# Performance work log

Measured on AMD Instinct MI355X. Metric: run time of the kernel, lower is better.

Reference implementation:

```python
"""Hybrid parallel-branch backbone block for a flow-matching generator over latent tokens.

Inputs:  x (BATCH, SEQ, D_MODEL) noisy latent tokens (flattened GRID_W-wide grid),
         c (BATCH, D_MODEL) conditioning vector, ctx (BATCH, CTX_LEN, D_MODEL) context tokens,
         c_ctx (D_MODEL,) learned modulation vector for context tokens, plus per-layer weights
         stacked along a leading DEPTH axis.
Output:  (BATCH, SEQ, D_MODEL) latent stream after DEPTH layers and a final RMSNorm.

Each layer: adaLN-modulated RMSNorm -> one combined input projection partitioned among four
parallel mixers (bidirectional chunkwise retention, bidirectional S5 diagonal SSM + GLU,
short gated convolution, chunked gMLP spatial gating) -> per-branch projection to D_MODEL ->
per-channel sigmoid-gated merge -> one output projection -> gated residual; then
adaLN-modulated RMSNorm -> SwiGLU FFN -> gated residual. Context tokens use the same weights,
are modulated by c_ctx and read only context; latent tokens read context + latent.
"""
import math
import jax, jax.numpy as jnp
from jax import lax
import numpy as np

D_MODEL = 2048
BATCH = 1
SEQ = 8192
DEPTH = 4

GRID_W = 64
CTX_LEN = 256
BRANCH_W = 512
N_BRANCH = 4
N_SECTIONS = 10
RET_HEADS = 4
RET_DK = BRANCH_W // RET_HEADS
RET_CHUNK = 128
ROPE_BASE = 10000.0
S5_GROUP = 16
S5_GROUPS = BRANCH_W // S5_GROUP
S5_STATE = 64
CONV_W = 3
CMLP_CHUNK = 128
CMLP_GROUPS = 4
CMLP_GW = BRANCH_W // CMLP_GROUPS
D_FF = ((8 * D_MODEL + 3 * 256 - 1) // (3 * 256)) * 256
EPS = 1e-6


F32 = jnp.float32


def rms_norm(x, g):
    xf = x.astype(F32)
    y = xf * lax.rsqrt(jnp.mean(xf * xf, axis=-1, keepdims=True) + EPS)
    return (y * g.astype(F32)).astype(x.dtype)


def layer_norm(x, g, b):
    xf = x.astype(F32)
    mu = jnp.mean(xf, axis=-1, keepdims=True)
    var = jnp.mean(jnp.square(xf - mu), axis=-1, keepdims=True)
    return ((xf - mu) * lax.rsqrt(var + EPS) * g.astype(F32) + b.astype(F32)).astype(x.dtype)


def modulate(x, g, shift, scale):
    return rms_norm(x, g) * (1 + scale) + shift


def swiglu(h, w1, w3, w2):
    return (jax.nn.silu(h @ w1) * (h @ w3)) @ w2


def rope_tables(rows):
    row = jnp.broadcast_to(jnp.arange(rows)[:, None], (rows, GRID_W)).reshape(-1).astype(F32)
    col = jnp.broadcast_to(jnp.arange(GRID_W)[None, :], (rows, GRID_W)).reshape(-1).astype(F32)
    nf = RET_DK // 4
    freqs = ROPE_BASE ** (-jnp.arange(nf, dtype=F32) / nf)
    ang = jnp.concatenate([row[:, None] * freqs, col[:, None] * freqs], axis=-1)
    return jnp.cos(ang), jnp.sin(ang)


def rope(t, cos, sin):
    t1, t2 = t[..., :RET_DK // 2], t[..., RET_DK // 2:]
    return jnp.concatenate([t1 * cos - t2 * sin, t1 * sin + t2 * cos], axis=-1)


def retention_scan(q, k, v, log_gamma, s0, include_diag):
    '''One direction of chunkwise retention. q (or None), k, v: (B,H,N,d) f32;
    log_gamma (H,); s0 (B,H,d,d). Returns (outputs or None, final state).'''
    b, h, n, d = k.shape
    nc = n // RET_CHUNK
    pos = jnp.arange(RET_CHUNK, dtype=F32)
    lg = log_gamma[:, None]
    kc = k.reshape(b, h, nc, RET_CHUNK, d)
    vc = v.reshape(b, h, nc, RET_CHUNK, d)
    k_decay = jnp.exp(lg * (RET_CHUNK - 1 - pos))
    chunk_kv = jnp.einsum('bhncd,bhnce->bhnde', kc * k_decay[None, :, None, :, None], vc)
    g_chunk = jnp.exp(log_gamma * RET_CHUNK)[None, :, None, None]

    def step(s, u):
        return g_chunk * s + u, s

    s_final, s_start = lax.scan(step, s0, jnp.moveaxis(chunk_kv, 2, 0))
    if q is None:
        return None, s_final
    s_start = jnp.moveaxis(s_start, 0, 2)
    qc = q.reshape(b, h, nc, RET_CHUNK, d)
    q_decay = jnp.exp(lg * (pos + 1.0))
    cross = jnp.einsum('bhncd,bhnde->bhnce', qc * q_decay[None, :, None, :, None], s_start)
    diff = pos[:, None] - pos[None, :]
    mask = diff >= 0 if include_diag else diff > 0
    dmat = jnp.where(mask, jnp.exp(lg[:, :, None] * jnp.maximum(diff, 0.0)), 0.0)
    scores = jnp.einsum('bhnid,bhnjd->bhnij', qc, kc) * dmat[None, :, None]
    intra = jnp.einsum('bhnij,bhnje->bhnie', scores, vc)
    return (intra + cross).reshape(b, h, n, d), s_final


def _heads(t):
    if t is None:
        return None
    b, n, _ = t.shape
    return t.reshape(b, n, RET_HEADS, RET_DK).transpose(0, 2, 1, 3).astype(F32)


def _flip(t):
    return None if t is None else t[:, :, ::-1]


def _retention_out(o, g):
    mu = jnp.mean(o, axis=-1, keepdims=True)
    var = jnp.mean(jnp.square(o - mu), axis=-1, keepdims=True)
    o = (o - mu) * lax.rsqrt(var + EPS)
    b, h, n, d = o.shape
    o = o.transpose(0, 2, 1, 3).reshape(b, n, h * d)
    return (o * jax.nn.silu(g.astype(F32))).astype(g.dtype)


def retention_mixer(q, k, v, g, qc, kc, vc, gc, decay_logit, cos, sin):
    lg = jax.nn.log_sigmoid(decay_logit.astype(F32))
    scale = RET_DK ** -0.5
    q = rope(_heads(q), cos, sin) * scale
    k = rope(_heads(k), cos, sin)
    v = _heads(v)
    qc = None if qc is None else _heads(qc) * scale
    kc, vc = _heads(kc), _heads(vc)
    s0 = jnp.zeros((k.shape[0], RET_HEADS, RET_DK, RET_DK), F32)
    oc_f, sc_f = retention_scan(qc, kc, vc, lg[0], s0, True)
    oc_b, sc_b = retention_scan(_flip(qc), _flip(kc), _flip(vc), lg[1], s0, False)
    ox_f, _ = retention_scan(q, k, v, lg[0], sc_f, True)
    ox_b, _ = retention_scan(_flip(q), _flip(k), _flip(v), lg[1], sc_b, False)
    y = _retention_out(ox_f + _flip(ox_b), g)
    yc = None if qc is None else _retention_out(oc_f + _flip(oc_b), gc)
    return y, yc


def s5_discretize(a_re, a_im, b_re, b_im, log_dt):
    dt = jnp.exp(log_dt)[:, None]
    mag = jnp.exp(dt * a_re)
    ang = dt * a_im
    ab_re, ab_im = mag * jnp.cos(ang), mag * jnp.sin(ang)
    nr, ni = ab_re - 1.0, ab_im
    den = a_re * a_re + a_im * a_im
    f_re = (nr * a_re + ni * a_im) / den
    f_im = (ni * a_re - nr * a_im) / den
    bb_re = f_re[..., None] * b_re - f_im[..., None] * b_im
    bb_im = f_re[..., None] * b_im + f_im[..., None] * b_re
    return ab_re, ab_im, bb_re, bb_im


def s5_scan(ug, ab_re, ab_im, bb_re, bb_im, s0_re, s0_im):
    '''ug (B,N,G,16) f32; returns states (B,N,G,P) real / imag parts.'''
    bu_re = jnp.einsum('bngc,gpc->bngp', ug, bb_re)
    bu_im = jnp.einsum('bngc,gpc->bngp', ug, bb_im)
    bu_re = bu_re.at[:, 0].add(ab_re * s0_re - ab_im * s0_im)
    bu_im = bu_im.at[:, 0].add(ab_re * s0_im + ab_im * s0_re)
    a_re = jnp.broadcast_to(ab_re, bu_re.shape)
    a_im = jnp.broadcast_to(ab_im, bu_im.shape)

    def combine(e1, e2):
        a1r, a1i, b1r, b1i = e1
        a2r, a2i, b2r, b2i = e2
        return (a2r * a1r - a2i * a1i, a2r * a1i + a2i * a1r,
                a2r * b1r - a2i * b1i + b2r, a2r * b1i + a2i * b1r + b2i)

    _, _, x_re, x_im = lax.associative_scan(combine, (a_re, a_im, bu_re, bu_im), axis=1)
    return x_re, x_im


def s5_readout(x_re, x_im, ug, c_re, c_im, d, w_glu):
    b, n = ug.shape[:2]
    y = (jnp.einsum('bngp,gcp->bngc', x_re, c_re.astype(F32))
         - jnp.einsum('bngp,gcp->bngc', x_im, c_im.astype(F32))
         + d.astype(F32).reshape(S5_GROUPS, S5_GROUP) * ug)
    y = jax.nn.gelu(y.reshape(b, n, BRANCH_W))
    return y * jax.nn.sigmoid(y @ w_glu.astype(F32))


def s5_mixer(u, uc, a_re, a_im, b_re, b_im, c_re, c_im, d, log_dt, w_glu, need_ctx):
    b, n, _ = u.shape
    ug = u.astype(F32).reshape(b, n, S5_GROUPS, S5_GROUP)
    ucg = uc.astype(F32).reshape(b, uc.shape[1], S5_GROUPS, S5_GROUP)
    a_re, a_im = a_re.astype(F32), a_im.astype(F32)
    disc = [s5_discretize(a_re, a_im, b_re[i].astype(F32), b_im[i].astype(F32),
                          log_dt[i].astype(F32)) for i in range(2)]
    s0 = jnp.zeros((b, S5_GROUPS, S5_STATE), F32)
    cf_re, cf_im = s5_scan(ucg, *disc[0], s0, s0)
    cb_re, cb_im = s5_scan(ucg[:, ::-1], *disc[1], s0, s0)
    xf_re, xf_im = s5_scan(ug, *disc[0], cf_re[:, -1], cf_im[:, -1])
    xb_re, xb_im = s5_scan(ug[:, ::-1], *disc[1], cb_re[:, -1], cb_im[:, -1])
    y = s5_readout(xf_re + xb_re[:, ::-1], xf_im + xb_im[:, ::-1], ug,
                   c_re, c_im, d, w_glu).astype(u.dtype)
    if not need_ctx:
        return y, None
    yc = s5_readout(cf_re + cb_re[:, ::-1], cf_im + cb_im[:, ::-1], ucg,
                    c_re, c_im, d, w_glu).astype(uc.dtype)
    return y, yc


def conv_mixer(xin, bg, cg, conv_w):
    z = cg * xin
    y = lax.conv_general_dilated(z, conv_w[:, None, :], window_strides=(1,),
                                 padding=((CONV_W // 2, CONV_W // 2),),
                                 dimension_numbers=('NWC', 'WIO', 'NWC'),
                                 feature_group_count=BRANCH_W)
    return bg * y


def chunk_mlp_mixer(gu, gv, ln_g, ln_b, w_s, b_s):
    u = jax.nn.gelu(gu)
    v = layer_norm(jax.nn.gelu(gv), ln_g, ln_b)
    b, n, _ = v.shape
    vg = v.reshape(b, n // CMLP_CHUNK, CMLP_CHUNK, CMLP_GROUPS, CMLP_GW)
    mixed = jnp.einsum('bnpgc,gqp->bnqgc', vg, w_s) + b_s.T[None, None, :, :, None]
    return u * mixed.reshape(b, n, BRANCH_W)


def merge_branches(h, outs, w_branch, w_merge, b_merge, w_out):
    o = jnp.stack(outs, axis=2)
    ybr = jnp.einsum('bnke,ked->bnkd', o, w_branch)
    b, n, _ = h.shape
    gates = jax.nn.sigmoid(h @ w_merge + b_merge).reshape(b, n, N_BRANCH, D_MODEL)
    return jnp.sum(gates * ybr, axis=2) @ w_out


def mixing_sublayer(h, hc, cos, sin, need_ctx, w_in, ret_decay_logit, s5_a_re, s5_a_im,
                    s5_b_re, s5_b_im, s5_c_re, s5_c_im, s5_d, s5_log_dt, s5_w_glu, conv_w,
                    cmlp_ln_g, cmlp_ln_b, cmlp_ws, cmlp_bs, w_branch, w_merge, b_merge, w_out):
    q, k, v, g, u, cx, cb, cc, gu, gv = jnp.split(h @ w_in, N_SECTIONS, axis=-1)
    if need_ctx:
        qc, kc, vc, gc, uc, cxc, cbc, ccc, guc, gvc = jnp.split(hc @ w_in, N_SECTIONS, axis=-1)
    else:
        qc = gc = None
        kc, vc = jnp.split(hc @ w_in[:, 1 * BRANCH_W:3 * BRANCH_W], 2, axis=-1)
        uc = hc @ w_in[:, 4 * BRANCH_W:5 * BRANCH_W]
    y_ret, yc_ret = retention_mixer(q, k, v, g, qc, kc, vc, gc, ret_decay_logit, cos, sin)
    y_s5, yc_s5 = s5_mixer(u, uc, s5_a_re, s5_a_im, s5_b_re, s5_b_im, s5_c_re, s5_c_im,
                           s5_d, s5_log_dt, s5_w_glu, need_ctx)
    y = merge_branches(h, [y_ret, y_s5, conv_mixer(cx, cb, cc, conv_w),
                           chunk_mlp_mixer(gu, gv, cmlp_ln_g, cmlp_ln_b, cmlp_ws, cmlp_bs)],
                       w_branch, w_merge, b_merge, w_out)
    if not need_ctx:
        return y, None
    yc = merge_branches(hc, [yc_ret, yc_s5, conv_mixer(cxc, cbc, ccc, conv_w),
                             chunk_mlp_mixer(guc, gvc, cmlp_ln_g, cmlp_ln_b, cmlp_ws, cmlp_bs)],
                        w_branch, w_merge, b_merge, w_out)
    return y, yc


def setup_inputs(seed: int = 0) -> dict:
    key = jax.random.key(seed)
    ks = jax.random.split(key, 32)
    L, D, BW, F = DEPTH, D_MODEL, BRANCH_W, D_FF
    G, P, GC = S5_GROUPS, S5_STATE, S5_GROUP

    def nrm(i, shape, scale):
        return jax.random.normal(ks[i], shape, F32) * scale

    hh = np.arange(RET_HEADS, dtype=np.float32)
    gamma0 = 1.0 - 2.0 ** (-5.0 - hh)
    logit0 = jnp.asarray(np.log(gamma0 / (1.0 - gamma0)), F32)
    return {
        'x': nrm(0, (BATCH, SEQ, D), 1.0),
        'c': nrm(1, (BATCH, D), 1.0),
        'ctx': nrm(2, (BATCH, CTX_LEN, D), 1.0),
        'c_ctx': nrm(3, (D,), 1.0),
        'ada_w': nrm(4, (L, D, 6 * D), 0.5 * D ** -0.5),
        'ada_b': nrm(5, (L, 6 * D), 0.02),
        'norm1_g': 1.0 + nrm(6, (L, D), 0.02),
        'norm2_g': 1.0 + nrm(7, (L, D), 0.02),
        'w_in': nrm(8, (L, D, N_SECTIONS * BW), D ** -0.5),
        'ret_decay_logit': logit0 + nrm(9, (L, 2, RET_HEADS), 0.05),
        's5_a_re': -0.5 + nrm(10, (L, G, P), 0.01),
        's5_a_im': jnp.pi * jnp.arange(P, dtype=F32) + nrm(11, (L, G, P), 0.01),
        's5_b_re': nrm(12, (L, 2, G, P, GC), (2.0 * GC) ** -0.5),
        's5_b_im': nrm(13, (L, 2, G, P, GC), (2.0 * GC) ** -0.5),
        's5_c_re': nrm(14, (L, G, GC, P), (2.0 * P) ** -0.5),
        's5_c_im': nrm(15, (L, G, GC, P), (2.0 * P) ** -0.5),
        's5_d': nrm(16, (L, BW), 1.0),
        's5_log_dt': jax.random.uniform(ks[17], (L, 2, G), F32,
                                        minval=math.log(1e-3), maxval=math.log(1e-1)),
        's5_w_glu': nrm(18, (L, BW, BW), BW ** -0.5),
        'conv_w': nrm(19, (L, CONV_W, BW), CONV_W ** -0.5),
        'cmlp_ln_g': 1.0 + nrm(20, (L, BW), 0.02),
        'cmlp_ln_b': nrm(21, (L, BW), 0.02),
        'cmlp_ws': nrm(22, (L, CMLP_GROUPS, CMLP_CHUNK, CMLP_CHUNK), CMLP_CHUNK ** -0.5),
        'cmlp_bs': 1.0 + nrm(23, (L, CMLP_GROUPS, CMLP_CHUNK), 0.1),
        'w_branch': nrm(24, (L, N_BRANCH, BW, D), BW ** -0.5),
        'w_merge': nrm(25, (L, D, N_BRANCH * D), D ** -0.5),
        'b_merge': nrm(26, (L, N_BRANCH * D), 0.02),
        'w_out': nrm(27, (L, D, D), D ** -0.5),
        'ffn_w1': nrm(28, (L, D, F), D ** -0.5),
        'ffn_w3': nrm(29, (L, D, F), D ** -0.5),
        'ffn_w2': nrm(30, (L, F, D), F ** -0.5),
        'final_norm_g': 1.0 + nrm(31, (D,), 0.02),
    }


def reference(x, c, ctx, c_ctx, ada_w, ada_b, norm1_g, norm2_g, w_in, ret_decay_logit,
              s5_a_re, s5_a_im, s5_b_re, s5_b_im, s5_c_re, s5_c_im, s5_d, s5_log_dt,
              s5_w_glu, conv_w, cmlp_ln_g, cmlp_ln_b, cmlp_ws, cmlp_bs, w_branch, w_merge,
              b_merge, w_out, ffn_w1, ffn_w3, ffn_w2, final_norm_g):
    rows = x.shape[1] // GRID_W
    cos, sin = rope_tables(rows)
    silu_c = jax.nn.silu(c)
    silu_cc = jax.nn.silu(c_ctx)
    xc = ctx
    for l in range(DEPTH):
        need_ctx = l < DEPTH - 1
        mod = silu_c @ ada_w[l] + ada_b[l]
        modc = silu_cc @ ada_w[l] + ada_b[l]
        sh1, sc1, g1, sh2, sc2, g2 = [m[:, None, :] for m in jnp.split(mod, 6, axis=-1)]
        sh1c, sc1c, g1c, sh2c, sc2c, g2c = jnp.split(modc, 6, axis=-1)
        h = modulate(x, norm1_g[l], sh1, sc1)
        hc = modulate(xc, norm1_g[l], sh1c, sc1c)
        y, yc = mixing_sublayer(h, hc, cos, sin, need_ctx, w_in[l], ret_decay_logit[l],
                                s5_a_re[l], s5_a_im[l], s5_b_re[l], s5_b_im[l], s5_c_re[l],
                                s5_c_im[l], s5_d[l], s5_log_dt[l], s5_w_glu[l], conv_w[l],
                                cmlp_ln_g[l], cmlp_ln_b[l], cmlp_ws[l], cmlp_bs[l],
                                w_branch[l], w_merge[l], b_merge[l], w_out[l])
        x = x + g1 * y
        x = x + g2 * swiglu(modulate(x, norm2_g[l], sh2, sc2), ffn_w1[l], ffn_w3[l], ffn_w2[l])
        if need_ctx:
            xc = xc + g1c * yc
            xc = xc + g2c * swiglu(modulate(xc, norm2_g[l], sh2c, sc2c),
                                   ffn_w1[l], ffn_w3[l], ffn_w2[l])
    return rms_norm(x, final_norm_g)
```

## Files before the change

kernel.hip:

```cpp
#include <hip/hip_runtime.h>
#include <cstdio>
#include <cstdint>
#define LAS __attribute__((address_space(3)))
namespace pg8 {
#define PG8_LAS __attribute__((address_space(3)))
typedef unsigned short bf16_t;
typedef short bf16x8 __attribute__((ext_vector_type(8)));
typedef float f32x4 __attribute__((ext_vector_type(4)));
typedef unsigned u32x4 __attribute__((ext_vector_type(4)));
constexpr int BM = 256, BK = 64, HALF = 128, HTB = HALF * BK * 2  , STAGE_BYTES = 8 * HTB, NXCD = 8, WGM = 3;

__host__ __device__ __forceinline__ int lds_byte(int r, int c) { const int st = (r >> 4) * 2 + (c >> 5), rr = r & 15, cc = c & 31, ob = rr * 64 + cc * 2; return st * 1024 + (ob ^ (((ob >> 9) & 1) << 5)); }
__host__ __device__ __forceinline__ void stage_rc(int b, int& R, int& C) { const int st = b / 1024, sb = b % 1024, swz = sb ^ (((sb >> 9) & 1) << 5); R = (st >> 1) * 16 + swz / 64; C = (st & 1) * 32 + (swz % 64) / 2; }
__host__ __device__ __forceinline__ int perm32(int rho) { const int n = rho >> 4, i = rho & 15; return 8 * (i >> 2) + 4 * n + (i & 3); }

struct Unit { int pm, pn, k0, nt; };
struct Gemm { const bf16_t* A; const bf16_t* Bt; int M, N, K; };

struct StaticOrder {
    int nM, nN, nwg, G, c, nt;
    __host__ __device__ void init(int M, int N, int K, int G_, int c_) { nM = M / BM; nN = N / BM; nwg = nM * nN; G = G_; c = c_; nt = K / BK; }
    __host__ __device__ bool next(int i, Unit& u) const {
        const long L = (long)i * G + c; if (L >= nwg) return false;
        int wgid = (int)L; { const int q = nwg / NXCD, r = nwg % NXCD, xcd = wgid % NXCD, off = wgid / NXCD; wgid = (xcd < r ? xcd * (q + 1) : r * (q + 1) + (xcd - r) * q) + off; }
        const int nig = WGM * nN, gid = wgid / nig, fm = gid * WGM, gsz = (nM - fm) < WGM ? (nM - fm) : WGM;
        u.pm = fm + ((wgid % nig) % gsz); u.pn = (wgid % nig) / gsz; u.k0 = 0; u.nt = nt; return true;
    }
    __device__ __forceinline__ void a_ready(const Unit&) const {}
    __device__ __forceinline__ void done(const Unit&) const {}
};

typedef float f32x2_cv __attribute__((ext_vector_type(2))); typedef __bf16 bf16x2_cv __attribute__((ext_vector_type(2)));
__device__ __forceinline__ unsigned cvt_pk_bf16(float lo, float hi) { f32x2_cv v = {lo, hi}; bf16x2_cv b = __builtin_convertvector(v, bf16x2_cv); return __builtin_bit_cast(unsigned, b); }
typedef float f32x2 __attribute__((ext_vector_type(2)));
template <class Epi, class Sched, bool ALIGN_EPI = false, bool SP2 = false>
__device__ __forceinline__ void gemm_phase(PG8_LAS unsigned char* lds, const Gemm g, const Sched& S, const Epi& E, const int tid_in) {
    int tid_l = tid_in; asm volatile("" : "+v"(tid_l));
    const int tid = tid_l, wid = __builtin_amdgcn_readfirstlane(tid >> 6), lane = tid & 63, wr = wid >> 2, wc = wid & 3, fr = lane & 15, fq = lane >> 4;
    const int K = g.K;
    unsigned voffA[2], voffB[2];
#pragma unroll
    for (int i = 0; i < 2; ++i) { int R, C; stage_rc(tid * 16 + i * 8192, R, C); const int Rb = Epi::PERM ? ((R & ~31) + perm32(R & 31)) : R;
        voffA[i] = (unsigned)(R * K + C) * 2u; voffB[i] = (unsigned)(Rb * K + C) * 2u; }
    const size_t kstep = (size_t)(BK * 2);
    const size_t hstep = (size_t)HALF * K * 2;
    const size_t tstep = 2 * hstep;
    const unsigned ldsw = (unsigned)wid * 1024u;
    const int aoff = lds_byte(wr * 64 + fr, fq * 8), boff = lds_byte(wc * 32 + fr, fq * 8);
#define PG8_SA(b, h) (((b) * 2 + (h)) * HTB)
#define PG8_SB(b, h) ((4 + (b) * 2 + (h)) * HTB)
#define PG8_STAGE(bufoff, gbase, voff) do { _Pragma("unroll") for (int _i = 0; _i < 2; ++_i) \
        __builtin_amdgcn_global_load_lds((const unsigned*)((const char*)(gbase) + (voff)[_i]), (PG8_LAS unsigned*)(lds + (bufoff) + ldsw + _i * 8192), 16, 0, 0); } while (0)
#define PG8_LDA(dst, b, h) do { _Pragma("unroll") for (int m = 0; m < 4; ++m) _Pragma("unroll") for (int k = 0; k < 2; ++k) dst[m][k] = *(const PG8_LAS bf16x8*)(lds + PG8_SA(b, h) + aoff + m * 2048 + k * 1024); } while (0)
#define PG8_LDB(dst, b, h) do { _Pragma("unroll") for (int n = 0; n < 2; ++n) _Pragma("unroll") for (int k = 0; k < 2; ++k) dst[n][k] = *(const PG8_LAS bf16x8*)(lds + PG8_SB(b, h) + boff + n * 2048 + k * 1024); } while (0)
#define PG8_MMA(ai, bj, At, Bt) do { __builtin_amdgcn_s_setprio(1); _Pragma("unroll") for (int m = 0; m < 4; ++m) _Pragma("unroll") for (int n = 0; n < 2; ++n) _Pragma("unroll") for (int k = 0; k < 2; ++k) \
        acc[ai][bj][m][n] = __builtin_amdgcn_mfma_f32_16x16x32_bf16(Bt[n][k], At[m][k], acc[ai][bj][m][n], 0, 0, 0); __builtin_amdgcn_s_setprio(0); } while (0)
#define PG8_WAIT_V(n) asm volatile("s_waitcnt vmcnt(" #n ")" ::: "memory")
#define PG8_WAIT_L(n) asm volatile("s_waitcnt lgkmcnt(" #n ")" ::: "memory")
#define PG8_BAR __builtin_amdgcn_s_barrier()
#define PG8_SCHED __builtin_amdgcn_sched_barrier(0)
    Unit cur, nxt; int ui = 0;
    if (!S.next(0, cur)) return;
    f32x4 acc[2][2][4][2];
#pragma unroll
    for (int a = 0; a < 2; ++a)
#pragma unroll
        for (int b = 0; b < 2; ++b)
#pragma unroll
            for (int m = 0; m < 4; ++m)
#pragma unroll
                for (int n = 0; n < 2; ++n) acc[a][b][m][n] = (f32x4){0.f, 0.f, 0.f, 0.f};
    bf16x8 At[4][2], B0[2][2], B1[2][2];
    const char* cA = (const char*)g.A + (size_t)cur.pm * tstep + (size_t)cur.k0 * 2; const char* cB = (const char*)g.Bt + (size_t)cur.pn * tstep + (size_t)cur.k0 * 2;
    S.a_ready(cur);
    if constexpr (SP2) {
        PG8_STAGE(PG8_SB(0, 0), cB, voffB); PG8_STAGE(PG8_SB(0, 1), cB + hstep, voffB); PG8_STAGE(PG8_SA(0, 0), cA, voffA); PG8_STAGE(PG8_SA(0, 1), cA + hstep, voffA);
        if (wr == 1) PG8_BAR;
        PG8_WAIT_V(2); PG8_BAR;
        PG8_STAGE(PG8_SB(1, 0), cB + kstep, voffB); PG8_STAGE(PG8_SA(1, 0), cA + kstep, voffA); PG8_STAGE(PG8_SB(1, 1), cB + hstep + kstep, voffB);
        PG8_WAIT_V(6); PG8_BAR;
    } else {
        PG8_STAGE(PG8_SB(0, 0), cB, voffB); PG8_STAGE(PG8_SA(0, 0), cA, voffA); PG8_STAGE(PG8_SB(0, 1), cB + hstep, voffB); PG8_STAGE(PG8_SA(0, 1), cA + hstep, voffA);
        if (wr == 1) PG8_BAR;
        PG8_WAIT_V(4); PG8_BAR;
        PG8_STAGE(PG8_SB(1, 0), cB + kstep, voffB); PG8_STAGE(PG8_SA(1, 0), cA + kstep, voffA); PG8_STAGE(PG8_SB(1, 1), cB + hstep + kstep, voffB);
        PG8_WAIT_V(6); PG8_BAR;
    }
    for (;;) {
        const bool has_next = S.next(ui + 1, nxt);
        const char* nA = has_next ? (const char*)g.A + (size_t)nxt.pm * tstep + (size_t)nxt.k0 * 2 : cA; const char* nB = has_next ? (const char*)g.Bt + (size_t)nxt.pn * tstep + (size_t)nxt.k0 * 2 : cB;
        const int nt = cur.nt;
        for (int t = 0; t < nt; t += 2) {
            const bool last = (t == nt - 2);
            const char* a1 = cA + (size_t)(t + 1) * kstep;
            const char* a2 = last ? nA : cA + (size_t)(t + 2) * kstep; const char* b2 = last ? nB : cB + (size_t)(t + 2) * kstep;
            const char* a3 = a2 + kstep; const char* b3 = b2 + kstep;
            if (last && has_next) S.a_ready(nxt);
            if constexpr (SP2) {
            PG8_LDB(B0, 0, 0); PG8_LDB(B1, 0, 1); PG8_SCHED; PG8_LDA(At, 0, 0); PG8_STAGE(PG8_SA(1, 1), a1 + hstep, voffA);
            PG8_WAIT_V(8); PG8_WAIT_L(0); PG8_BAR; PG8_MMA(0, 0, At, B0); PG8_MMA(0, 1, At, B1); PG8_BAR; PG8_SCHED;
            PG8_LDA(At, 0, 1); PG8_STAGE(PG8_SB(0, 0), b2, voffB); PG8_STAGE(PG8_SB(0, 1), b2 + hstep, voffB); PG8_STAGE(PG8_SA(0, 0), a2, voffA);
            PG8_WAIT_V(8); PG8_WAIT_L(0); PG8_BAR; PG8_MMA(1, 0, At, B0); PG8_MMA(1, 1, At, B1); PG8_BAR; PG8_SCHED;
            PG8_LDB(B0, 1, 0); PG8_LDB(B1, 1, 1); PG8_SCHED; PG8_LDA(At, 1, 0); PG8_STAGE(PG8_SA(0, 1), a2 + hstep, voffA);
            PG8_WAIT_V(8); PG8_WAIT_L(0); PG8_BAR; PG8_MMA(0, 0, At, B0); PG8_MMA(0, 1, At, B1); PG8_BAR; PG8_SCHED;
            PG8_LDA(At, 1, 1); PG8_STAGE(PG8_SB(1, 0), b3, voffB); PG8_STAGE(PG8_SB(1, 1), b3 + hstep, voffB); PG8_STAGE(PG8_SA(1, 0), a3, voffA);
            PG8_WAIT_V(8); PG8_WAIT_L(0); PG8_BAR; PG8_MMA(1, 0, At, B0); PG8_MMA(1, 1, At, B1); PG8_BAR; PG8_SCHED;
            } else {
            PG8_LDB(B0, 0, 0); PG8_SCHED; PG8_LDA(At, 0, 0); PG8_STAGE(PG8_SA(1, 1), a1 + hstep, voffA);
            PG8_WAIT_L(8); PG8_BAR; PG8_WAIT_L(0); PG8_MMA(0, 0, At, B0); PG8_BAR; PG8_SCHED;
            PG8_LDB(B1, 0, 1); PG8_STAGE(PG8_SB(0, 0), b2, voffB);
            PG8_BAR; PG8_WAIT_L(0); PG8_MMA(0, 1, At, B1); PG8_BAR;
            PG8_LDA(At, 0, 1); PG8_STAGE(PG8_SA(0, 0), a2, voffA);
            PG8_BAR; PG8_WAIT_L(0); PG8_MMA(1, 0, At, B0); PG8_BAR; PG8_SCHED;
            PG8_STAGE(PG8_SB(0, 1), b2 + hstep, voffB);
            PG8_WAIT_V(6); PG8_BAR; PG8_MMA(1, 1, At, B1); PG8_BAR;
            PG8_LDB(B0, 1, 0); PG8_SCHED; PG8_LDA(At, 1, 0); PG8_STAGE(PG8_SA(0, 1), a2 + hstep, voffA);
            PG8_WAIT_L(8); PG8_BAR; PG8_WAIT_L(0); PG8_MMA(0, 0, At, B0); PG8_BAR; PG8_SCHED;
            PG8_LDB(B1, 1, 1); PG8_STAGE(PG8_SB(1, 0), b3, voffB);
            PG8_BAR; PG8_WAIT_L(0); PG8_MMA(0, 1, At, B1); PG8_BAR;
            PG8_LDA(At, 1, 1); PG8_STAGE(PG8_SA(1, 0), a3, voffA);
            PG8_BAR; PG8_WAIT_L(0); PG8_MMA(1, 0, At, B0); PG8_BAR; PG8_SCHED;
            PG8_STAGE(PG8_SB(1, 1), b3 + hstep, voffB);
            PG8_WAIT_V(6); PG8_BAR; PG8_MMA(1, 1, At, B1); PG8_BAR;
            }
        }
        if constexpr (ALIGN_EPI) { if (wr == 0) PG8_BAR; }
        if constexpr (!Epi::AFTER_DRAIN) { E(acc, cur, wr, wc, fr, fq); S.done(cur); }
        if (!has_next) break;
#pragma unroll
        for (int a = 0; a < 2; ++a)
#pragma unroll
            for (int b = 0; b < 2; ++b)
#pragma unroll
                for (int m = 0; m < 4; ++m)
#pragma unroll
                    for (int n = 0; n < 2; ++n) acc[a][b][m][n] = (f32x4){0.f, 0.f, 0.f, 0.f};
        cur = nxt; cA = nA; cB = nB; ++ui;
        if constexpr (ALIGN_EPI) { if (wr == 1) PG8_BAR; }
    }
    PG8_WAIT_V(0);
    if constexpr (!ALIGN_EPI) { if (wr == 0) PG8_BAR; }
    PG8_BAR;
    if constexpr (Epi::AFTER_DRAIN) { E.fused(acc, cur, wr, wc, fr, fq, lds, wid, lane); S.done(cur); }
#undef PG8_SA
#undef PG8_SB
#undef PG8_STAGE
#undef PG8_LDA
#undef PG8_LDB
#undef PG8_MMA
#undef PG8_WAIT_V
#undef PG8_WAIT_L
#undef PG8_BAR
#undef PG8_SCHED
}
}
#define XB_TMO      128
#define XB_XCNT(j)  (256  + 64 * (j))
#define XB_XSUB(j)  (1280 + 64 * (j))
#define XB_XGEN(j)  (2304 + 64 * (j))
#define XB_TOP      3328
#define XB_TOPGEN   3392
#define XCD_BAR_WORDS 3456
#define XB_SPIN_CAP (1u << 18)

__device__ __forceinline__ unsigned xb_ld(unsigned* p)              { return __hip_atomic_load(p, __ATOMIC_RELAXED, __HIP_MEMORY_SCOPE_AGENT); }
__device__ __forceinline__ unsigned xb_add(unsigned* p, unsigned v) { return __hip_atomic_fetch_add(p, v, __ATOMIC_RELAXED, __HIP_MEMORY_SCOPE_AGENT); }
__device__ __forceinline__ unsigned xb_xcc_id() { return (unsigned)__builtin_amdgcn_s_getreg((3 << 11) | 20) & 0xFu; }
#define XB_SPIN(cond, bar) do { unsigned _sp = 0; while (cond) { __builtin_amdgcn_s_sleep(1); \
    if ((++_sp & 255u) == 0u) { if (xb_ld(&(bar)[XB_TMO])) break; if (_sp > XB_SPIN_CAP) { atomicAdd(&(bar)[XB_TMO], 1u); break; } } } } while (0)

struct XcdBarrier {
    unsigned* bar; unsigned x; unsigned w;
    volatile LAS unsigned* st;
};

__device__ __forceinline__ XcdBarrier xcd_barrier_post(unsigned* bar, volatile LAS unsigned* st) {
    XcdBarrier b; b.bar = bar; b.x = xb_xcc_id(); b.st = st; b.w = (unsigned)__builtin_amdgcn_readfirstlane((int)(threadIdx.x >> 6));
    if (threadIdx.x == 0) (void)xb_add(&bar[XB_XCNT(b.x)], 1u);
    return b;
}
__device__ __forceinline__ void xcd_barrier_complete(unsigned* bar, unsigned x, unsigned& nloc, unsigned& nx) {
    const unsigned G = gridDim.x * gridDim.y * gridDim.z;
    unsigned sum, cnt, mine, sp = 0u;
    for (;;) {
        sum = 0u; cnt = 0u; mine = 0u;
#pragma unroll
        for (unsigned j = 0; j < 16; ++j) { const unsigned c = xb_ld(&bar[XB_XCNT(j)]); sum += c; cnt += (c > 0u) ? 1u : 0u; mine = (j == x) ? c : mine; }
        if (sum == G) break;
        __builtin_amdgcn_s_sleep(1);
        if ((++sp & 255u) == 0u) { if (xb_ld(&bar[XB_TMO])) break; if (sp > XB_SPIN_CAP) { atomicAdd(&bar[XB_TMO], 1u); break; } }
    }
    nloc = mine > 0u ? mine : 1u; nx = cnt > 0u ? cnt : 1u;
}

__device__ __forceinline__ void xcd_barrier(const XcdBarrier& b) {
    asm volatile("s_waitcnt vmcnt(0)" ::: "memory");
    __syncthreads();
    if (b.w == 0u && __builtin_amdgcn_mbcnt_hi(~0u, __builtin_amdgcn_mbcnt_lo(~0u, 0u)) == 0u) {
        unsigned* bar = b.bar;
        __builtin_amdgcn_s_waitcnt(0);
        unsigned nloc = b.st[0], nx = b.st[1];
        if (nloc == 0u) { xcd_barrier_complete(bar, b.x, nloc, nx); b.st[0] = nloc; b.st[1] = nx; }
        const unsigned old = xb_add(&bar[XB_XSUB(b.x)], 1u);
        const unsigned gen = old / nloc;
        if (old + 1u == (gen + 1u) * nloc) {
            __builtin_amdgcn_fence(__ATOMIC_RELEASE, "agent");
            asm volatile("s_waitcnt vmcnt(0)" ::: "memory");
            const unsigned og = xb_add(&bar[XB_TOP], 1u);
            const unsigned tg = og / nx;
            if (og + 1u == (tg + 1u) * nx) xb_add(&bar[XB_TOPGEN], 1u);
            else XB_SPIN(xb_ld(&bar[XB_TOPGEN]) == tg, bar);
            __builtin_amdgcn_fence(__ATOMIC_ACQUIRE, "agent");
            xb_add(&bar[XB_XGEN(b.x)], 1u);
            asm volatile("s_waitcnt vmcnt(0)" ::: "memory");
        } else {
            XB_SPIN(xb_ld(&bar[XB_XGEN(b.x)]) == gen, bar);
            __builtin_amdgcn_fence(__ATOMIC_ACQUIRE, "agent");
            asm volatile("s_waitcnt vmcnt(0)" ::: "memory");
        }
    }
    __syncthreads();
}

typedef unsigned short bf16;
typedef short bf16x8 __attribute__((ext_vector_type(8)));
typedef float f32x4 __attribute__((ext_vector_type(4)));
typedef unsigned u32x4 __attribute__((ext_vector_type(4)));
typedef unsigned u32x2 __attribute__((ext_vector_type(2)));
typedef float f32x2 __attribute__((ext_vector_type(2)));

constexpr int DM = 2048, SEQ = 8192, CTXL = 256, NR = SEQ + CTXL, DEPTH = 4, BW = 512, PROJW = 5120, DFF = 5632;
constexpr int NCH = NR / 128;
constexpr float EPS = 1e-6f;
constexpr int NWAVES = 8, NTHR = 512;
constexpr int LDT = 136;

constexpr size_t WS_CTL = 0, CTL_BYTES = 1u << 20, CTL_ZERO = 32768;
constexpr size_t LW_WIN = 0;
constexpr size_t LW_WM  = LW_WIN + (size_t)PROJW * DM * 2;
constexpr size_t LW_WB  = LW_WM + (size_t)8192 * DM * 2;
constexpr size_t LW_WO  = LW_WB + (size_t)4 * DM * BW * 2;
constexpr size_t LW_W13 = LW_WO + (size_t)DM * DM * 2;
constexpr size_t LW_W2  = LW_W13 + (size_t)2 * DFF * DM * 2;
constexpr size_t LW_WGLU = LW_W2 + (size_t)DM * DFF * 2;
constexpr size_t LW_WS  = LW_WGLU + (size_t)BW * BW * 2;
constexpr size_t LW_STRIDE = LW_WS + (size_t)4 * 128 * 128 * 2;
constexpr size_t WS_W = CTL_BYTES;
constexpr size_t WS_X = WS_W + DEPTH * LW_STRIDE;
constexpr size_t WS_H = WS_X + (size_t)NR * DM * 4;
constexpr size_t WS_PROJ = WS_H + (size_t)NR * DM * 2;
constexpr size_t WS_O = WS_PROJ + (size_t)NR * PROJW * 2;
constexpr size_t WS_YP = WS_O + (size_t)4 * NR * BW * 2;
constexpr size_t WS_T = WS_YP;
constexpr size_t WS_G = WS_YP + (size_t)NR * 8192 * 2;
constexpr size_t WS_MRG = WS_G + (size_t)NR * 8192 * 2;
constexpr size_t WS_PART = WS_MRG + (size_t)NR * DM * 2;
constexpr size_t WS_S5Y = WS_PART + (size_t)11 * 256 * DM * 4;
constexpr size_t WS_KVT = WS_S5Y + (size_t)NR * BW * 2;
constexpr size_t WS_ST = WS_KVT + (size_t)2 * NCH * 4 * 16384 * 4;
constexpr size_t WS_S5E = WS_ST + (size_t)2 * NCH * 4 * 16384 * 2;
constexpr size_t WS_S5XS = WS_S5E + (size_t)2 * NCH * 32 * 64 * 8;
constexpr size_t WS_MODP = WS_S5XS + (size_t)2 * NCH * 32 * 64 * 8;
constexpr size_t WS_MOD = WS_MODP + (size_t)32 * 4 * 2 * 12288 * 4;
constexpr size_t WS_COS = WS_MOD + (size_t)4 * 2 * 12288 * 4;
constexpr size_t WS_SIN = WS_COS + (size_t)SEQ * 64 * 4;
constexpr size_t WS_S5AB = WS_SIN + (size_t)SEQ * 64 * 4;
constexpr size_t WS_S5AL = WS_S5AB + (size_t)4 * 2 * 32 * 64 * 8;
constexpr size_t WS_S5BW = WS_S5AL + (size_t)4 * 2 * 32 * 64 * 8;
constexpr size_t WS_S5CW = WS_S5BW + (size_t)4 * 2 * 32 * 128 * 32 * 2;
constexpr size_t WS_S5BB = WS_S5CW + (size_t)4 * 32 * 16 * 128 * 2;
constexpr size_t WS_GST = WS_S5BB + (size_t)4 * 2 * 32 * 64 * 16 * 8;
constexpr size_t WS_END = WS_GST + (size_t)NR * 8 * 8;

constexpr int MISC_OFF = 143360, LDS_BYTES = 147456;

enum { I_X = 0, I_C, I_CTX, I_CCTX, I_ADAW, I_ADAB, I_N1G, I_N2G, I_WIN, I_DECAY, I_S5ARE, I_S5AIM, I_S5BRE, I_S5BIM, I_S5CRE, I_S5CIM, I_S5D, I_S5LDT,
       I_WGLU, I_CONVW, I_LNG, I_LNB, I_CWS, I_CBS, I_WBR, I_WMERGE, I_BMERGE, I_WOUT, I_W1, I_W3, I_W2, I_FNG, N_IN };

struct Args { const float* in[N_IN]; float* out; unsigned char* ws; int ph_lo, ph_hi; };

struct Frame { LAS unsigned char* lds; int tid, lane, wave, G, gw, NGW, bid, z; };
__device__ __forceinline__ int lane_id() { return (int)__builtin_amdgcn_mbcnt_hi(~0u, __builtin_amdgcn_mbcnt_lo(~0u, 0u)); }
__device__ __forceinline__ Frame relaunder(const Frame& F0) { Frame F = F0; int w = F0.wave, z = 0, b = F0.bid, g = F0.G; asm volatile("" : "+s"(w), "+s"(z), "+s"(b), "+s"(g)); int ln = lane_id(); asm volatile("" : "+v"(ln)); F.wave = w; F.lane = ln; F.tid = w * 64 + ln; F.z = z; F.bid = b; F.G = g; F.gw = b * 8 + w; F.NGW = g * 8; return F; }

#define LDS_WAIT() asm volatile("s_waitcnt lgkmcnt(0)" ::: "memory")

__device__ __forceinline__ unsigned f2bf(float f) { unsigned u = __builtin_bit_cast(unsigned, f); return (u + 0x7fffu + ((u >> 16) & 1u)) >> 16; }
__device__ __forceinline__ unsigned pk2(float lo, float hi) { return pg8::cvt_pk_bf16(lo, hi); }
__device__ __forceinline__ float bflo(unsigned w) { return __builtin_bit_cast(float, w << 16); }
__device__ __forceinline__ float bfhi(unsigned w) { return __builtin_bit_cast(float, w & 0xffff0000u); }
__device__ __forceinline__ float bf2f(bf16 b) { return __builtin_bit_cast(float, (unsigned)b << 16); }
__device__ __forceinline__ void unpack8(const u32x4 w, float (&f)[8]) {
    f[0] = bflo(w.x); f[1] = bfhi(w.x); f[2] = bflo(w.y); f[3] = bfhi(w.y); f[4] = bflo(w.z); f[5] = bfhi(w.z); f[6] = bflo(w.w); f[7] = bfhi(w.w); }
__device__ __forceinline__ u32x4 pack8(const float (&f)[8]) { u32x4 w; w.x = pk2(f[0], f[1]); w.y = pk2(f[2], f[3]); w.z = pk2(f[4], f[5]); w.w = pk2(f[6], f[7]); return w; }
__device__ __forceinline__ float wave_sum(float v) {
#pragma unroll
    for (int o = 1; o < 64; o <<= 1) v += __shfl_xor(v, o);
    return v;
}
__device__ __forceinline__ float sigmoid_fast(float x) { return __builtin_amdgcn_rcpf(1.f + __builtin_amdgcn_exp2f(-1.4426950408889634f * x)); }
__device__ __forceinline__ float silu_fast(float x) { return x * sigmoid_fast(x); }
__device__ __forceinline__ f32x4 sig4_t(const f32x4 t) { f32x4 e; e[0] = __builtin_amdgcn_exp2f(t[0]); e[1] = __builtin_amdgcn_exp2f(t[1]); e[2] = __builtin_amdgcn_exp2f(t[2]); e[3] = __builtin_amdgcn_exp2f(t[3]);
    const f32x4 d = e + 1.f; f32x4 r; r[0] = __builtin_amdgcn_rcpf(d[0]); r[1] = __builtin_amdgcn_rcpf(d[1]); r[2] = __builtin_amdgcn_rcpf(d[2]); r[3] = __builtin_amdgcn_rcpf(d[3]); return r; }
__device__ __forceinline__ float gelu_tanh(float x) { const float t = x * (x * x * -0.10294324f + -2.3022082f); return x * __builtin_amdgcn_rcpf(1.f + __builtin_amdgcn_exp2f(t)); }
__device__ __forceinline__ float silu_acc(float x) { return x / (1.f + expf(-x)); }

template <int NT>
__device__ __forceinline__ void mma_nt(f32x4 (&acc)[NT], const LAS bf16* A, int lda, const LAS bf16* Bt, int ldb, int K, int lane) {
    const int fr = lane & 15, fq = lane >> 4;
    const LAS bf16* ap = A + fr * lda + 8 * fq;
    const LAS bf16* bp = Bt + fr * ldb + 8 * fq;
    for (int k0 = 0; k0 < K; k0 += 32) {
        const bf16x8 a = *(const LAS bf16x8*)(ap + k0);
#pragma unroll
        for (int n = 0; n < NT; ++n) {
            const bf16x8 b = *(const LAS bf16x8*)(bp + n * 16 * ldb + k0);
            acc[n] = __builtin_amdgcn_mfma_f32_16x16x32_bf16(b, a, acc[n], 0, 0, 0);
        }
    }
}

#ifndef PROBE_KIND
#define PROBE_KIND -1
#endif
#define PREPS(k) ((PROBE_KIND == (k)) ? 2 : 1)
struct RowId { __device__ __forceinline__ int operator()(int n) const { return n; } };
template <int M> struct RowW13 { __device__ __forceinline__ int operator()(int n) const { const int pn = n >> 7, o = n & 127; const int wc = o >> 5, fq = (o >> 3) & 3, bj = (o >> 2) & 1, i = o & 3;
    return 256 * pn + 128 * bj + 32 * wc + 16 * M + 4 * fq + i; } };
template <class RowMap>
__device__ __forceinline__ void transpose2(const Frame& F, const float* src, size_t ldsrc, int K, int N, bf16* dst, int ld_dst, const RowMap rm, int lo, int hi, int wid, int nw) {
    LAS bf16* t = (LAS bf16*)(F.lds + F.wave * 16384);
    const int nblk = N / 64, lane = F.lane, q = lane >> 4, n4 = 4 * (lane & 15);
    for (int it = lo + wid; it < hi; it += nw) {
        const int kb = it / nblk, nb = it % nblk, k0 = 64 * kb, n0 = 64 * nb;
        const float* sp = src + (size_t)(k0 + 16 * q) * ldsrc + n0 + n4;
        f32x4 v[16];
#pragma unroll
        for (int r = 0; r < 16; ++r) v[r] = *(const f32x4*)(sp + (size_t)r * ldsrc);
#pragma unroll
        for (int rq = 0; rq < 4; ++rq)
#pragma unroll
            for (int j = 0; j < 4; ++j) { u32x2 w; w.x = pk2(v[4 * rq][j], v[4 * rq + 1][j]); w.y = pk2(v[4 * rq + 2][j], v[4 * rq + 3][j]);
                *(LAS u32x2*)(t + (n4 + j) * 72 + 16 * q + 4 * rq) = w; }
        LDS_WAIT();
#pragma unroll
        for (int j = 0; j < 8; ++j) { const int n = (lane >> 3) + 8 * j, c = lane & 7;
            *(u32x4*)(dst + (size_t)rm(n0 + n) * ld_dst + k0 + 8 * c) = *(const LAS u32x4*)(t + n * 72 + 8 * c); }
        LDS_WAIT();
    }
}

constexpr int CT_WB = 0, CT_WO = CT_WB + 4 * 8 * 32, CT_W1 = CT_WO + 32 * 32, CT_W3 = CT_W1 + 32 * 88, CT_W2 = CT_W3 + 32 * 88, CT_WIN = CT_W2 + 88 * 32, CT_WM = CT_WIN + 32 * 80, CT_WG = CT_WM + 32 * 128, CT_END = CT_WG + 64;
__device__ __forceinline__ void convert_tiles(const Frame& F, const Args& P, int l, int a, int b, int wid, int nw) {
#define CT_SEG(off, cnt, call) do { const int lo_ = (a > (off) ? a : (off)) - (off), hi_ = (b < (off) + (cnt) ? b : (off) + (cnt)) - (off); if (lo_ < hi_) { const int lo = lo_, hi = hi_; call; } } while (0)
    if (l >= 0 && a < CT_WIN) {
        unsigned char* lw = (P.ws + F.z) + WS_W + (size_t)l * LW_STRIDE;
#pragma unroll 1
        for (int k = 0; k < 4; ++k)
            CT_SEG(CT_WB + k * 256, 256, transpose2(F, P.in[I_WBR + F.z] + ((size_t)l * 4 + k) * BW * DM, DM, BW, DM, (bf16*)(lw + LW_WB) + (size_t)k * DM * BW, BW, RowId{}, lo, hi, wid, nw));
        CT_SEG(CT_WO, 32 * 32, transpose2(F, P.in[I_WOUT + F.z] + (size_t)l * DM * DM, DM, DM, DM, (bf16*)(lw + LW_WO), DM, RowId{}, lo, hi, wid, nw));
        CT_SEG(CT_W1, 32 * 88, transpose2(F, P.in[I_W1 + F.z] + (size_t)l * DM * DFF, DFF, DM, DFF, (bf16*)(lw + LW_W13), DM, RowW13<0>{}, lo, hi, wid, nw));
        CT_SEG(CT_W3, 32 * 88, transpose2(F, P.in[I_W3 + F.z] + (size_t)l * DM * DFF, DFF, DM, DFF, (bf16*)(lw + LW_W13), DM, RowW13<1>{}, lo, hi, wid, nw));
        CT_SEG(CT_W2, 88 * 32, transpose2(F, P.in[I_W2 + F.z] + (size_t)l * DFF * DM, DM, DFF, DM, (bf16*)(lw + LW_W2), DFF, RowId{}, lo, hi, wid, nw));
    }
    if (l + 1 < DEPTH && b > CT_WIN) {
        const int l1 = l + 1; unsigned char* lw = (P.ws + F.z) + WS_W + (size_t)l1 * LW_STRIDE;
        CT_SEG(CT_WIN, 32 * 80, transpose2(F, P.in[I_WIN + F.z] + (size_t)l1 * DM * PROJW, PROJW, DM, PROJW, (bf16*)(lw + LW_WIN), DM, RowId{}, lo, hi, wid, nw));
        CT_SEG(CT_WM, 32 * 128, transpose2(F, P.in[I_WMERGE + F.z] + (size_t)l1 * DM * 8192, 8192, DM, 8192, (bf16*)(lw + LW_WM), DM, RowId{}, lo, hi, wid, nw));
        CT_SEG(CT_WG, 64, transpose2(F, P.in[I_WGLU + F.z] + (size_t)l1 * BW * BW, BW, BW, BW, (bf16*)(lw + LW_WGLU), BW, RowId{}, lo, hi, wid, nw));
    }
#undef CT_SEG
}
#ifndef CT_G1P
#define CT_G1P 4816
#endif
#ifndef CT_GLU
#define CT_GLU 2200
#endif
#ifndef CT_YP
#define CT_YP 1800
#endif
#ifndef CT_WOP
#define CT_WOP 2600
#endif
#ifndef CT_F1P
#define CT_F1P 3800
#endif
#ifndef CT_F2P
#define CT_F2P 2000
#endif
constexpr int CT_R0 = CT_G1P, CT_R1 = CT_R0 + CT_GLU, CT_R2 = CT_R1 + CT_YP, CT_R3 = CT_R2 + CT_WOP, CT_R4 = CT_R3 + CT_F1P, CT_C = CT_R4 + CT_F2P;
static_assert(CT_C <= CT_END, "shadow conversion ranges exceed a layer's tile list");
#define SHADOW(first, lo, hi) do { if (F.G == 256 && F.bid >= (first)) { const Frame Fc = relaunder(F0); convert_tiles(Fc, P, l, (lo), (hi), (Fc.bid - (first)) * NWAVES + Fc.wave, (Fc.G - (first)) * NWAVES); } } while (0)
constexpr int CT_L3A = CT_W2 - 1800, CT_L3B = CT_W2;
static_assert(CT_L3B <= CT_W2 && CT_R0 >= CT_W1 && CT_R3 >= CT_W2 && CT_R4 >= CT_WIN, "conversion deadlines");

__device__ __forceinline__ void prologue_a(const Frame& F, const Args& P) {
    unsigned char* ws = (P.ws + F.z);
    for (int l = 0; l < DEPTH; ++l) {
        if (l == 0) convert_tiles(F, P, -1, CT_WIN, CT_END, F.gw, F.NGW);
        if (F.G != 256) convert_tiles(F, P, l, 0, CT_END, F.gw, F.NGW);
        unsigned char* lw = ws + WS_W + (size_t)l * LW_STRIDE;
        { const float* s = P.in[I_CWS + F.z] + (size_t)l * 4 * 128 * 128; bf16* d = (bf16*)(lw + LW_WS);
          for (int i = F.bid * NTHR + F.tid; i < 4 * 128 * 128; i += F.G * NTHR) d[i] = (bf16)f2bf(s[i]); }
    }
    __syncthreads();
    {
        LAS float* sl = (LAS float*)F.lds; LAS float* sc = sl + DM;
        for (int i = F.tid; i < DM; i += NTHR) { sl[i] = silu_acc(P.in[I_C + F.z][i]); sc[i] = silu_acc(P.in[I_CCTX + F.z][i]); }
        __syncthreads();
        float* MODP = (float*)(ws + WS_MODP);
        for (int rr = 0; rr < PREPS(31); ++rr)
        for (int it = F.bid; it < 4 * 6 * 32; it += F.G) {
            const int l = it / 192, r = it % 192, jb = r >> 5, sli = r & 31, j = jb * 2048 + 4 * F.tid, i0 = sli * 64;
            const float* w = P.in[I_ADAW + F.z] + ((size_t)l * DM + i0) * 12288 + j;
            f32x4 a0 = (f32x4){0.f, 0.f, 0.f, 0.f}, a1 = a0;
#pragma unroll 32
            for (int i = 0; i < 64; ++i) { const f32x4 wv = *(const f32x4*)(w + (size_t)i * 12288); a0 = a0 + wv * sl[i0 + i]; a1 = a1 + wv * sc[i0 + i]; }
            *(f32x4*)(MODP + ((size_t)(sli * 4 + l) * 2 + 0) * 12288 + j) = a0; *(f32x4*)(MODP + ((size_t)(sli * 4 + l) * 2 + 1) * 12288 + j) = a1;
        }
    }
    const int gt = F.bid * NTHR + F.tid, GT = F.G * NTHR;
    for (int rr = 0; rr < PREPS(32); ++rr)
    for (int idx = gt; idx < 4 * 2 * 32 * 128; idx += GT) {
        const int n = idx & 127, p = n >> 1, ri = n & 1, g = (idx >> 7) & 31, dir = (idx >> 12) & 1, l = idx >> 13;
        const float a_re = P.in[I_S5ARE + F.z][(l * 32 + g) * 64 + p], a_im = P.in[I_S5AIM + F.z][(l * 32 + g) * 64 + p];
        const float dt = expf(P.in[I_S5LDT + F.z][(l * 2 + dir) * 32 + g]);
        const float mag = expf(dt * a_re), ang = dt * a_im, abr = mag * cosf(ang), abi = mag * sinf(ang);
        const float nr = abr - 1.f, ni = abi, den = a_re * a_re + a_im * a_im;
        const float fre = (nr * a_re + ni * a_im) / den, fim = (ni * a_re - nr * a_im) / den;
        const size_t bi = ((size_t)((l * 2 + dir) * 32 + g) * 64 + p) * 16;
        const float* bre = P.in[I_S5BRE + F.z] + bi; const float* bim = P.in[I_S5BIM + F.z] + bi;
        bf16* bw = (bf16*)(ws + WS_S5BW) + (size_t)idx * 32;
        float* bbf = (float*)(ws + WS_S5BB) + ((size_t)(((l * 2 + dir) * 32 + g) * 64 + p) * 16) * 2 + ri;
        f32x4 brv[4], biv[4];
#pragma unroll
        for (int c4 = 0; c4 < 4; ++c4) { brv[c4] = *(const f32x4*)(bre + 4 * c4); biv[c4] = *(const f32x4*)(bim + 4 * c4); }
#pragma unroll
        for (int c = 0; c < 16; ++c) { const float br_ = brv[c >> 2][c & 3], bi_ = biv[c >> 2][c & 3]; const float v = ri ? (fre * bi_ + fim * br_) : (fre * br_ - fim * bi_);
            bbf[2 * c] = v;
            const unsigned hi = f2bf(v); const float hf = __builtin_bit_cast(float, hi << 16); bw[c] = (bf16)hi; bw[16 + c] = (bf16)f2bf(v - hf); }
        if (ri == 0) { const int i2 = ((l * 2 + dir) * 32 + g) * 64 + p;
            ((float2*)(ws + WS_S5AB))[i2] = make_float2(abr, abi);
            float pr = abr, pi = abi;
            for (int s2 = 0; s2 < 7; ++s2) { const float t = pr * pr - pi * pi; pi = 2.f * pr * pi; pr = t; }
            ((float2*)(ws + WS_S5AL))[i2] = make_float2(pr, pi); }
    }
    for (int rr = 0; rr < PREPS(32); ++rr)
    for (int idx = gt; idx < 4 * 32 * 16 * 128; idx += GT) {
        const int n = idx & 127, p = n >> 1, ch = (idx >> 7) & 15, lg = idx >> 11;
        const size_t ci = ((size_t)lg * 16 + ch) * 64 + p;
        ((bf16*)(ws + WS_S5CW))[idx] = (bf16)f2bf((n & 1) ? -P.in[I_S5CIM + F.z][ci] : P.in[I_S5CRE + F.z][ci]);
    }
    {
        float* COS = (float*)(ws + WS_COS); float* SIN = (float*)(ws + WS_SIN);
        for (int idx = gt; idx < 192 * 32; idx += GT) {
            const int r = idx >> 5, j = idx & 31;
            const float fr = expf(-((float)j / 32.f) * 9.210340371976184f);
            const float ang = (float)(r < 128 ? r : r - 128) * fr;
            COS[idx] = cosf(ang); SIN[idx] = sinf(ang);
        }
    }
}
__device__ __forceinline__ void prologue_b(const Frame& F, const Args& P) {
    const float* MODP = (const float*)((P.ws + F.z) + WS_MODP); float* MOD = (float*)((P.ws + F.z) + WS_MOD);
    for (int idx = F.bid * NTHR + F.tid; idx < 4 * 2 * 12288; idx += F.G * NTHR) {
        const int l = idx / 24576, j = idx % 12288;
        float s = P.in[I_ADAB + F.z][l * 12288 + j];
        float pv[32];
#pragma unroll
        for (int k = 0; k < 32; ++k) pv[k] = MODP[(size_t)k * 98304 + idx];
#pragma unroll
        for (int k = 0; k < 32; ++k) s += pv[k];
        MOD[idx] = s;
    }
}

__device__ __forceinline__ void load_row(f32x4 (&v)[8], const void* base, int f32src, size_t row, int lane) {
    if (f32src) {
#pragma unroll
        for (int j = 0; j < 8; ++j) v[j] = *((const f32x4*)((const float*)base + row * DM) + lane + 64 * j);
    } else {
        u32x2 w[8];
#pragma unroll
        for (int j = 0; j < 8; ++j) w[j] = *((const u32x2*)((const bf16*)base + row * DM) + lane + 64 * j);
#pragma unroll
        for (int j = 0; j < 8; ++j) { v[j].x = __uint_as_float(w[j].x << 16); v[j].y = __uint_as_float(w[j].x & 0xffff0000u); v[j].z = __uint_as_float(w[j].y << 16); v[j].w = __uint_as_float(w[j].y & 0xffff0000u); }
    }
}
__device__ __forceinline__ void norm_phase(const Frame& F, const Args& P, int l, const float* gvec, int ish, int isc, int npart, const float* gate_ctx, const void* rd_lat, int lat_f32, const void* rd_ctx, int ctx_f32) {
    LAS float* ga = (LAS float*)F.lds; LAS float* sh = ga + 2 * DM;
    LAS float* gc = sh + 2 * DM;
    f32x4 vn[8];
    if (F.gw < NR) { if (F.gw < CTXL) load_row(vn, rd_ctx, ctx_f32, F.gw, F.lane); else load_row(vn, rd_lat, lat_f32, F.gw, F.lane); }
    if (npart > 0) for (int i = F.tid; i < DM; i += NTHR) gc[i] = gate_ctx[i];
    const float* MOD = (const float*)((P.ws + F.z) + WS_MOD) + (size_t)l * 2 * 12288;
    for (int i = F.tid; i < 2 * DM; i += NTHR) { const int s = i / DM, c = i % DM; ga[i] = gvec[c] * (1.f + MOD[s * 12288 + isc * DM + c]); sh[i] = MOD[s * 12288 + ish * DM + c]; }
    __syncthreads();
    bf16* X = (bf16*)((P.ws + F.z) + WS_X); bf16* H = (bf16*)((P.ws + F.z) + WS_H); const float* PART = (const float*)((P.ws + F.z) + WS_PART);
    for (int row = F.gw; row < NR; row += F.NGW) {
        const int s = row < CTXL ? 1 : 0;
        f32x4 v[8]; float ss = 0.f;
#pragma unroll
        for (int j = 0; j < 8; ++j) v[j] = vn[j];
        if (row + F.NGW < NR) load_row(vn, rd_lat, lat_f32, row + F.NGW, F.lane);
        if (row < CTXL && npart > 0) {
            u32x2* xr = (u32x2*)(X + (size_t)row * DM) + F.lane;
#pragma unroll
            for (int j = 0; j < 8; ++j) { f32x4 pv[11];
#pragma unroll
                for (int q = 0; q < 11; ++q) pv[q] = q < npart ? *((const f32x4*)(PART + ((size_t)q * 256 + row) * DM) + F.lane + 64 * j) : (f32x4){0.f, 0.f, 0.f, 0.f};
                f32x4 a = pv[0];
#pragma unroll
                for (int q = 1; q < 11; ++q) a = a + pv[q];
                v[j] = v[j] + a * *(const LAS f32x4*)(gc + 4 * F.lane + 256 * j); u32x2 w; w.x = pk2(v[j].x, v[j].y); w.y = pk2(v[j].z, v[j].w); xr[64 * j] = w; }
        }
#pragma unroll
        for (int j = 0; j < 8; ++j) { ss += (v[j].x * v[j].x + v[j].y * v[j].y) + (v[j].z * v[j].z + v[j].w * v[j].w); }
        const float rstd = 1.f / sqrtf(wave_sum(ss) * (1.f / DM) + EPS);
        u32x2* o = (u32x2*)(H + (size_t)row * DM) + F.lane;
#pragma unroll
        for (int j = 0; j < 8; ++j) { const f32x4 g4 = *(const LAS f32x4*)(ga + s * DM + 4 * F.lane + 256 * j), s4 = *(const LAS f32x4*)(sh + s * DM + 4 * F.lane + 256 * j);
            u32x2 w; w.x = pk2(v[j].x * rstd * g4.x + s4.x, v[j].y * rstd * g4.y + s4.y); w.y = pk2(v[j].z * rstd * g4.z + s4.z, v[j].w * rstd * g4.w + s4.w); o[64 * j] = w; }
    }
}
__device__ __forceinline__ void final_norm(const Frame& F, const Args& P) {
    const bf16* X = (const bf16*)((P.ws + F.z) + WS_X); const float* g = P.in[I_FNG + F.z];
    f32x4 vn[8];
    if (CTXL + F.gw < NR) load_row(vn, X, 0, CTXL + F.gw, F.lane);
    for (int row = CTXL + F.gw; row < NR; row += F.NGW) {
        f32x4 v[8]; float ss = 0.f;
#pragma unroll
        for (int j = 0; j < 8; ++j) v[j] = vn[j];
        if (row + F.NGW < NR) load_row(vn, X, 0, row + F.NGW, F.lane);
#pragma unroll
        for (int j = 0; j < 8; ++j) ss += (v[j].x * v[j].x + v[j].y * v[j].y) + (v[j].z * v[j].z + v[j].w * v[j].w);
        const float rstd = 1.f / sqrtf(wave_sum(ss) * (1.f / DM) + EPS);
        f32x4* o = (f32x4*)(P.out + (size_t)(row - CTXL) * DM) + F.lane;
#pragma unroll
        for (int j = 0; j < 8; ++j) { const f32x4 g4 = *((const f32x4*)g + F.lane + 64 * j); o[64 * j] = v[j] * rstd * g4; }
    }
}

using pg8::Unit;
__device__ __forceinline__ unsigned q8(float g) { return (unsigned)(g * 255.f + 0.5f); }
struct EpiG1 {
    static constexpr bool PERM = true, AFTER_DRAIN = false;
    bf16* PROJ; bf16* G; const float* bias; int pn_off; float* GST;
    __device__ __forceinline__ void operator()(const f32x4 (&acc)[2][2][4][2], const Unit& u0, int wr, int wc, int fr, int fq) const {
        Unit u = u0; u.pn += pn_off;
        const int row0 = u.pm * 256 + wr * 64 + fr;
        if (u.pn < 20) {
            const int col0 = u.pn * 256 + wc * 32 + 8 * fq;
#pragma unroll
            for (int ai = 0; ai < 2; ++ai)
#pragma unroll
                for (int m = 0; m < 4; ++m) { bf16* rowp = PROJ + (size_t)(row0 + ai * 128 + m * 16) * PROJW + col0;
#pragma unroll
                    for (int bj = 0; bj < 2; ++bj) { const f32x4 v0 = acc[ai][bj][m][0], v1 = acc[ai][bj][m][1];
                        u32x4 w; w.x = pg8::cvt_pk_bf16(v0[0], v0[1]); w.y = pg8::cvt_pk_bf16(v0[2], v0[3]); w.z = pg8::cvt_pk_bf16(v1[0], v1[1]); w.w = pg8::cvt_pk_bf16(v1[2], v1[3]);
                        *(u32x4*)(rowp + bj * 128) = w; } }
            if (u.pn == 18 || u.pn == 19) {
#pragma unroll
                for (int ai = 0; ai < 2; ++ai)
#pragma unroll
                    for (int m = 0; m < 4; ++m) { float s = 0.f, s2 = 0.f;
#pragma unroll
                        for (int bj = 0; bj < 2; ++bj)
#pragma unroll
                            for (int n = 0; n < 2; ++n)
#pragma unroll
                                for (int i = 0; i < 4; i += 2) { const unsigned pw = pg8::cvt_pk_bf16(acc[ai][bj][m][n][i], acc[ai][bj][m][n][i + 1]); const float g0 = gelu_tanh(bflo(pw)), g1 = gelu_tanh(bfhi(pw)); s += g0 + g1; s2 += g0 * g0 + g1 * g1; }
                        s += __shfl_xor(s, 16); s += __shfl_xor(s, 32); s2 += __shfl_xor(s2, 16); s2 += __shfl_xor(s2, 32);
                        if (fq == 0) *(f32x2*)(GST + ((size_t)(row0 + ai * 128 + m * 16) * 8 + (u.pn - 18) * 4 + wc) * 2) = (f32x2){s, s2}; }
            }
        } else {
            const int col0 = (u.pn - 20) * 256 + wc * 32 + 8 * fq;
            f32x4 bv[2][2];
#pragma unroll
            for (int bj = 0; bj < 2; ++bj)
#pragma unroll
                for (int n = 0; n < 2; ++n) bv[bj][n] = *(const f32x4*)(bias + col0 + bj * 128 + 4 * n) * -1.4426950408889634f;
#pragma unroll
            for (int ai = 0; ai < 2; ++ai)
#pragma unroll
                for (int m = 0; m < 4; ++m) { unsigned char* rowp = (unsigned char*)G + (size_t)(row0 + ai * 128 + m * 16) * 8192 + col0;
#pragma unroll
                    for (int bj = 0; bj < 2; ++bj) { const f32x4 g0 = sig4_t(acc[ai][bj][m][0] * -1.4426950408889634f + bv[bj][0]) * 255.f + 0.5f, g1 = sig4_t(acc[ai][bj][m][1] * -1.4426950408889634f + bv[bj][1]) * 255.f + 0.5f;
                        u32x2 w; w.x = (unsigned)g0[0] | ((unsigned)g0[1] << 8) | ((unsigned)g0[2] << 16) | ((unsigned)g0[3] << 24);
                        w.y = (unsigned)g1[0] | ((unsigned)g1[1] << 8) | ((unsigned)g1[2] << 16) | ((unsigned)g1[3] << 24);
                        *(u32x2*)(rowp + bj * 128) = w; } }
        }
    }
};
struct EpiY {
    static constexpr bool PERM = true, AFTER_DRAIN = false;
    bf16* Y;
    __device__ __forceinline__ void operator()(const f32x4 (&acc)[2][2][4][2], const Unit& u, int wr, int wc, int fr, int fq) const {
        const int k = u.pn >> 3; const int row0 = (u.pm - 33 * k) * 256 + wr * 64 + fr, col0 = u.pn * 256 + wc * 32 + 8 * fq;
#pragma unroll
        for (int ai = 0; ai < 2; ++ai)
#pragma unroll
            for (int m = 0; m < 4; ++m) { bf16* rowp = Y + (size_t)(row0 + ai * 128 + m * 16) * 8192 + col0;
#pragma unroll
                for (int bj = 0; bj < 2; ++bj) { const f32x4 v0 = acc[ai][bj][m][0], v1 = acc[ai][bj][m][1];
                    u32x4 w; w.x = pg8::cvt_pk_bf16(v0[0], v0[1]); w.y = pg8::cvt_pk_bf16(v0[2], v0[3]); w.z = pg8::cvt_pk_bf16(v1[0], v1[1]); w.w = pg8::cvt_pk_bf16(v1[2], v1[3]);
                    *(u32x4*)(rowp + bj * 128) = w; } }
    }
};
struct EpiGlu {
    static constexpr bool PERM = true, AFTER_DRAIN = false;
    const bf16* S5Y; bf16* O1;
    __device__ __forceinline__ void operator()(const f32x4 (&acc)[2][2][4][2], const Unit& u, int wr, int wc, int fr, int fq) const {
        const int row0 = u.pm * 256 + wr * 64 + fr, col0 = u.pn * 256 + wc * 32 + 8 * fq;
#pragma unroll
        for (int ai = 0; ai < 2; ++ai)
#pragma unroll
            for (int m = 0; m < 4; ++m) { const size_t ro = (size_t)(row0 + ai * 128 + m * 16) * BW + col0;
#pragma unroll
                for (int bj = 0; bj < 2; ++bj) { const f32x4 v0 = acc[ai][bj][m][0], v1 = acc[ai][bj][m][1];
                    const u32x4 yw = *(const u32x4*)(S5Y + ro + bj * 128); float y[8]; unpack8(yw, y);
                    float o[8];
#pragma unroll
                    for (int i = 0; i < 4; ++i) { o[i] = sigmoid_fast(v0[i]) * y[i]; o[4 + i] = sigmoid_fast(v1[i]) * y[4 + i]; }
                    u32x4 w; w.x = pg8::cvt_pk_bf16(o[0], o[1]); w.y = pg8::cvt_pk_bf16(o[2], o[3]); w.z = pg8::cvt_pk_bf16(o[4], o[5]); w.w = pg8::cvt_pk_bf16(o[6], o[7]);
                    *(u32x4*)(O1 + ro + bj * 128) = w; } }
    }
};
struct EpiRes {
    static constexpr bool PERM = true, AFTER_DRAIN = false;
    bf16* X; const float* g_lat; float* PART; int dry; const void* Xr; int xr_f32;
    template <bool F32>
    __device__ __forceinline__ void latent(const f32x4 (&acc)[2][2][4][2], int row0, int col0) const {
        f32x4 gv[2][2];
#pragma unroll
        for (int bj = 0; bj < 2; ++bj)
#pragma unroll
            for (int n = 0; n < 2; ++n) gv[bj][n] = *(const f32x4*)(g_lat + col0 + bj * 128 + n * 4);
#pragma unroll
        for (int ai = 0; ai < 2; ++ai)
#pragma unroll
            for (int m = 0; m < 4; ++m) { const size_t off = (size_t)(row0 + ai * 128 + m * 16) * DM + col0;
#pragma unroll
                for (int bj = 0; bj < 2; ++bj) { f32x4 x0, x1;
                    if (F32) { const float* p = (const float*)Xr + off + bj * 128; x0 = *(const f32x4*)p; x1 = *(const f32x4*)(p + 4); }
                    else { const u32x4 r = *(const u32x4*)((const bf16*)Xr + off + bj * 128); float a[8]; unpack8(r, a); x0 = (f32x4){a[0], a[1], a[2], a[3]}; x1 = (f32x4){a[4], a[5], a[6], a[7]}; }
                    x0 = x0 + gv[bj][0] * acc[ai][bj][m][0]; x1 = x1 + gv[bj][1] * acc[ai][bj][m][1];
                    u32x4 w; w.x = pg8::cvt_pk_bf16(x0[0], x0[1]); w.y = pg8::cvt_pk_bf16(x0[2], x0[3]); w.z = pg8::cvt_pk_bf16(x1[0], x1[1]); w.w = pg8::cvt_pk_bf16(x1[2], x1[3]);
                    *(u32x4*)(X + off + bj * 128) = w; } }
    }
    __device__ __forceinline__ void operator()(const f32x4 (&acc)[2][2][4][2], const Unit& u, int wr, int wc, int fr, int fq) const {
        const int row0 = u.pm * 256 + wr * 64 + fr, col0 = u.pn * 256 + wc * 32 + 8 * fq;
        if (dry) return;
#ifdef EXP_NOSPLIT
        if (false) {
#else
        if (u.pm == 0) {
#endif
            float* base = PART + (size_t)(u.k0 / (u.nt * 64)) * 256 * DM;
#pragma unroll
            for (int ai = 0; ai < 2; ++ai)
#pragma unroll
                for (int m = 0; m < 4; ++m) { float* rowp = base + (size_t)(row0 + ai * 128 + m * 16) * DM + col0;
#pragma unroll
                    for (int bj = 0; bj < 2; ++bj)
#pragma unroll
                        for (int n = 0; n < 2; ++n) *(f32x4*)(rowp + bj * 128 + n * 4) = acc[ai][bj][m][n]; }
        } else {
            if (xr_f32) latent<true>(acc, row0, col0); else latent<false>(acc, row0, col0);
        }
    }
};
struct EpiFfn1 {
    static constexpr bool PERM = false, AFTER_DRAIN = false;
    bf16* T;
    __device__ __forceinline__ void operator()(const f32x4 (&acc)[2][2][4][2], const Unit& u, int wr, int wc, int fr, int fq) const {
        const int row0 = u.pm * 256 + wr * 64 + fr, col0 = u.pn * 128 + wc * 32 + 8 * fq;
#pragma unroll
        for (int ai = 0; ai < 2; ++ai)
#pragma unroll
            for (int m = 0; m < 4; ++m) { bf16* rowp = T + (size_t)(row0 + ai * 128 + m * 16) * DFF + col0;
                float o[8];
#pragma unroll
                for (int bj = 0; bj < 2; ++bj)
#pragma unroll
                    for (int i = 0; i < 4; ++i) o[4 * bj + i] = 0.f;
#pragma unroll
                for (int bj = 0; bj < 2; ++bj) { const f32x4 a = acc[ai][bj][m][0]; const f32x4 r = (a * acc[ai][bj][m][1]) * sig4_t(a * -1.4426950408889634f); o[4 * bj] = r[0]; o[4 * bj + 1] = r[1]; o[4 * bj + 2] = r[2]; o[4 * bj + 3] = r[3]; }
                u32x4 w; w.x = pg8::cvt_pk_bf16(o[0], o[1]); w.y = pg8::cvt_pk_bf16(o[2], o[3]); w.z = pg8::cvt_pk_bf16(o[4], o[5]); w.w = pg8::cvt_pk_bf16(o[6], o[7]);
                *(u32x4*)rowp = w; }
    }
};
struct YOrder {
    pg8::StaticOrder S; int rows;
    __device__ void init(int G, int c, int rows_) { rows = rows_; S.init(4 * rows_ * 256, DM, BW, G, c); }
    __device__ bool next(int i, Unit& u) const { if (!S.next(i, u)) return false; const int k = u.pm / rows, r = u.pm - k * rows; u.pm = k * 33 + (33 - rows) + r; u.pn += k * 8; return true; }
    __device__ __forceinline__ void a_ready(const Unit&) const {}
    __device__ __forceinline__ void done(const Unit&) const {}
};

struct SplitOrder {
    int G, c, nt_full, nsl, nt_sl, ctx;
    __device__ bool next(int i, Unit& u) const {
        const long L = (long)i * G + c;
        if (L < 256) { const int w = (int)L, x = w & 7, o = w >> 3;
            u.pm = 1 + x * 4 + (o & 3); u.pn = o >> 2; u.k0 = 0; u.nt = nt_full; return true; }
        const int j = (int)(L - 256);
#ifdef EXP_NOSPLIT
        if (ctx && j < 8) { u.pm = 0; u.pn = j; u.k0 = 0; u.nt = nt_full; return true; }
#else
        if (ctx && j < 8 * nsl) { u.pm = 0; u.pn = j & 7; u.k0 = (j >> 3) * nt_sl * 64; u.nt = nt_sl; return true; }
#endif
        return false;
    }
    __device__ __forceinline__ void a_ready(const Unit&) const {}
    __device__ __forceinline__ void done(const Unit&) const {}
};

__device__ __forceinline__ float log2_sigmoid(float x) { return -log1pf(expf(-x)) * 1.4426950408889634f; }
__device__ __forceinline__ float dec_lg(const Frame& F, const Args& P, int l, int dir, int h) { return log2_sigmoid(P.in[I_DECAY + F.z][(l * 2 + dir) * 4 + h]); }

__device__ __forceinline__ int rope_idx(int pos, int j0) { return ((j0 < 32) ? (pos >> 6) : 128 + (pos & 63)) * 32 + (j0 & 31); }
template <bool TRANS>
__device__ __forceinline__ void stage_qk(const Frame& F, const Args& P, LAS bf16* dst, int row0, int sec, int h, float scale) {
    const bf16* PROJ = (const bf16*)((P.ws + F.z) + WS_PROJ); const float* COS = (const float*)((P.ws + F.z) + WS_COS); const float* SIN = (const float*)((P.ws + F.z) + WS_SIN);
    const bool lat = row0 >= CTXL;
    if (!TRANS) {
#pragma unroll
        for (int rep = 0; rep < 2; ++rep) {
            const int w = F.tid + NTHR * rep, t = w >> 3, j0 = (w & 7) * 8;
            const bf16* kp = PROJ + (size_t)(row0 + t) * PROJW + sec * BW + h * 128;
            float a[8], b[8]; unpack8(*(const u32x4*)(kp + j0), a); unpack8(*(const u32x4*)(kp + 64 + j0), b);
            float o1[8], o2[8];
            if (lat) {
                const int pos = row0 + t - CTXL; const int ri = rope_idx(pos, j0); const float* cp = COS + ri; const float* sp = SIN + ri;
#pragma unroll
                for (int e = 0; e < 8; ++e) { const float c = cp[e], s = sp[e]; o1[e] = (a[e] * c - b[e] * s) * scale; o2[e] = (a[e] * s + b[e] * c) * scale; }
            } else {
#pragma unroll
                for (int e = 0; e < 8; ++e) { o1[e] = a[e] * scale; o2[e] = b[e] * scale; }
            }
            *(LAS u32x4*)(dst + t * LDT + j0) = pack8(o1); *(LAS u32x4*)(dst + t * LDT + 64 + j0) = pack8(o2);
        }
    } else {
        const int tp = F.tid >> 3, j0 = (F.tid & 7) * 8, t = 2 * tp;
        const bf16* kp = PROJ + (size_t)(row0 + t) * PROJW + sec * BW + h * 128;
        float a0[8], b0[8], a1[8], b1[8];
        unpack8(*(const u32x4*)(kp + j0), a0); unpack8(*(const u32x4*)(kp + 64 + j0), b0); unpack8(*(const u32x4*)(kp + PROJW + j0), a1); unpack8(*(const u32x4*)(kp + PROJW + 64 + j0), b1);
        if (lat) {
            const int pos = row0 + t - CTXL; const int ri = rope_idx(pos, j0), d1 = rope_idx(pos + 1, j0) - ri; const float* cp = COS + ri; const float* sp = SIN + ri;
#pragma unroll
            for (int e = 0; e < 8; ++e) { const float c0 = cp[e], s0 = sp[e], c1 = cp[d1 + e], s1 = sp[d1 + e];
                const float x0 = a0[e] * c0 - b0[e] * s0, y0 = a0[e] * s0 + b0[e] * c0, x1 = a1[e] * c1 - b1[e] * s1, y1 = a1[e] * s1 + b1[e] * c1;
                a0[e] = x0; b0[e] = y0; a1[e] = x1; b1[e] = y1; }
        }
#pragma unroll
        for (int e = 0; e < 8; ++e) { *(LAS unsigned*)(dst + (j0 + e) * LDT + t) = pk2(a0[e] * scale, a1[e] * scale); *(LAS unsigned*)(dst + (64 + j0 + e) * LDT + t) = pk2(b0[e] * scale, b1[e] * scale); }
    }
}
template <int MODE>
__device__ __forceinline__ void stage_vt(const Frame& F, const Args& P, LAS bf16* dst, LAS bf16* dst2, int row0, int h, float lg, float lg2) {
    const bf16* PROJ = (const bf16*)((P.ws + F.z) + WS_PROJ);
#pragma unroll
    for (int rep = 0; rep < 2; ++rep) {
        const int w = F.tid + NTHR * rep, tp = w >> 4, d0 = (w & 15) * 8, t = 2 * tp;
        const bf16* vp = PROJ + (size_t)(row0 + t) * PROJW + 2 * BW + h * 128 + d0;
        float v0[8], v1[8]; unpack8(*(const u32x4*)vp, v0); unpack8(*(const u32x4*)(vp + PROJW), v1);
        if (MODE == 0) {
#pragma unroll
            for (int e = 0; e < 8; ++e) *(LAS unsigned*)(dst + (d0 + e) * LDT + t) = pk2(v0[e], v1[e]);
        } else {
            const float f0 = exp2f(lg * (float)(127 - t)), f1 = exp2f(lg * (float)(126 - t)), b0 = exp2f(lg2 * (float)t), b1 = exp2f(lg2 * (float)(t + 1));
#pragma unroll
            for (int e = 0; e < 8; ++e) { *(LAS unsigned*)(dst + (d0 + e) * LDT + t) = pk2(v0[e] * f0, v1[e] * f1); *(LAS unsigned*)(dst2 + (d0 + e) * LDT + t) = pk2(v0[e] * b0, v1[e] * b1); }
        }
    }
}

__device__ __forceinline__ void ret_kv_phase(const Frame& F, const Args& P, int l, const int it) {
    LAS bf16* KT = (LAS bf16*)F.lds; LAS bf16* VF = KT + 128 * LDT; LAS bf16* VB = VF + 128 * LDT;
    float* KVT = (float*)((P.ws + F.z) + WS_KVT);
    const int fr = F.lane & 15, fq = F.lane >> 4;
    {
        const int c = it >> 2, h = it & 3, row0 = c * 128;
        __syncthreads();
        stage_qk<true>(F, P, KT, row0, 1, h, 1.f);
        stage_vt<1>(F, P, VF, VB, row0, h, dec_lg(F, P, l, 0, h), dec_lg(F, P, l, 1, h));
        __syncthreads();
        f32x4 af[8], ab[8];
#pragma unroll
        for (int n = 0; n < 8; ++n) { af[n] = (f32x4){0.f, 0.f, 0.f, 0.f}; ab[n] = (f32x4){0.f, 0.f, 0.f, 0.f}; }
        mma_nt<8>(af, VF + 16 * F.wave * LDT, LDT, KT, LDT, 128, F.lane);
        mma_nt<8>(ab, VB + 16 * F.wave * LDT, LDT, KT, LDT, 128, F.lane);
        float* of = KVT + ((((size_t)0 * NCH + c) * 4 + h) * 128 + 16 * F.wave + fr) * 128 + 4 * fq;
        float* ob = KVT + ((((size_t)1 * NCH + c) * 4 + h) * 128 + 16 * F.wave + fr) * 128 + 4 * fq;
#pragma unroll
        for (int n = 0; n < 8; ++n) { *(f32x4*)(of + 16 * n) = af[n]; *(f32x4*)(ob + 16 * n) = ab[n]; }
    }
}
__device__ __forceinline__ int bwd_chunk(int step) { return step < 2 ? 1 - step : NCH + 1 - step; }

__device__ __forceinline__ void s5_pass1(const Frame& F, const Args& P, int l) {
    LAS float* U = (LAS float*)(F.lds + F.wave * 17408);
    const bf16* PROJ = (const bf16*)((P.ws + F.z) + WS_PROJ);
    float2* E = (float2*)((P.ws + F.z) + WS_S5E);
    for (int it = F.gw; it < NCH * 32 * 2; it += F.NGW) {
        const int dir = it & 1, g = (it >> 1) & 31, c = it >> 6;
#pragma unroll
        for (int rr = 0; rr < 2; ++rr) { const int t = F.lane + 64 * rr; const bf16* up = PROJ + (size_t)(c * 128 + t) * PROJW + 4 * BW + g * 16;
            float a[8], b[8]; unpack8(*(const u32x4*)up, a); unpack8(*(const u32x4*)(up + 8), b);
#pragma unroll
            for (int e = 0; e < 8; ++e) { U[t * 16 + e] = a[e]; U[t * 16 + 8 + e] = b[e]; } }
        LDS_WAIT();
        const int idx = ((l * 2 + dir) * 32 + g) * 64 + F.lane;
        const float2 ab = ((const float2*)((P.ws + F.z) + WS_S5AB))[idx];
        float2 bb[16];
#pragma unroll
        for (int k = 0; k < 16; ++k) bb[k] = ((const float2*)((P.ws + F.z) + WS_S5BB))[(size_t)idx * 16 + k];
        float xr = 0.f, xi = 0.f;
        for (int s = 0; s < 128; ++s) {
            const int t = dir ? 127 - s : s;
            float u[16];
#pragma unroll
            for (int q = 0; q < 4; ++q) { const f32x4 uu = *(const LAS f32x4*)(U + t * 16 + 4 * q); u[4 * q] = uu.x; u[4 * q + 1] = uu.y; u[4 * q + 2] = uu.z; u[4 * q + 3] = uu.w; }
            float bur = 0.f, bui = 0.f;
#pragma unroll
            for (int k = 0; k < 16; ++k) { bur += bb[k].x * u[k]; bui += bb[k].y * u[k]; }
            const float nr = ab.x * xr - ab.y * xi + bur, ni = ab.x * xi + ab.y * xr + bui; xr = nr; xi = ni;
        }
        E[((size_t)(dir * NCH + c) * 32 + g) * 64 + F.lane] = make_float2(xr, xi);
        LDS_WAIT();
    }
}
constexpr int S5_LDS = 13312, S5_BUS = 132, S5_XS = 136;
__device__ __forceinline__ void conv_phase(const Frame& F, const Args& P, int l, int rank, int nblk) {
    const bf16* PROJ = (const bf16*)((P.ws + F.z) + WS_PROJ); bf16* O2 = (bf16*)((P.ws + F.z) + WS_O) + (size_t)2 * NR * BW;
    const float* cw = P.in[I_CONVW + F.z] + (size_t)l * 3 * BW;
    for (int idx = rank * NTHR + F.tid; idx < NR * 64; idx += nblk * NTHR) {
        const int row = idx >> 6, ch0 = (idx & 63) * 8;
        const int lo = row < CTXL ? 0 : CTXL, hi = row < CTXL ? CTXL : NR;
        float y[8];
#pragma unroll
        for (int e = 0; e < 8; ++e) y[e] = 0.f;
#pragma unroll
        for (int w = 0; w < 3; ++w) { const int r = row + w - 1;
            if (r >= lo && r < hi) { const bf16* pr = PROJ + (size_t)r * PROJW + ch0; float cx[8], cc[8]; unpack8(*(const u32x4*)(pr + 5 * BW), cx); unpack8(*(const u32x4*)(pr + 7 * BW), cc);
#pragma unroll
                for (int e = 0; e < 8; ++e) y[e] += cw[w * BW + ch0 + e] * (cc[e] * cx[e]); } }
        float cb[8]; unpack8(*(const u32x4*)(PROJ + (size_t)row * PROJW + 6 * BW + ch0), cb);
#pragma unroll
        for (int e = 0; e < 8; ++e) y[e] *= cb[e];
        *(u32x4*)(O2 + (size_t)row * BW + ch0) = pack8(y);
    }
}
__device__ __forceinline__ void gmlp_phase(const Frame& F, const Args& P, int l, const int it) {
    LAS bf16* VT = (LAS bf16*)F.lds; LAS bf16* WSL = VT + 128 * LDT; LAS float* mean = (LAS float*)(F.lds + 2 * 128 * LDT * 2); LAS float* rstd = mean + 128;
    const bf16* PROJ = (const bf16*)((P.ws + F.z) + WS_PROJ); bf16* O3 = (bf16*)((P.ws + F.z) + WS_O) + (size_t)3 * NR * BW;
    const float* lng = P.in[I_LNG + F.z] + (size_t)l * BW; const float* lnb = P.in[I_LNB + F.z] + (size_t)l * BW;
    const int fr = F.lane & 15, fq = F.lane >> 4;
    {
        const int c = it >> 2, g = it & 3, row0 = c * 128;
        __syncthreads();
        if (F.tid < 128) {
            const f32x4* gs = (const f32x4*)((const float*)((P.ws + F.z) + WS_GST) + (size_t)(row0 + F.tid) * 16);
            const f32x4 p0 = gs[0], p1 = gs[1], p2 = gs[2], p3 = gs[3];
            const float s = ((p0[0] + p0[2]) + (p1[0] + p1[2])) + ((p2[0] + p2[2]) + (p3[0] + p3[2])), s2 = ((p0[1] + p0[3]) + (p1[1] + p1[3])) + ((p2[1] + p2[3]) + (p3[1] + p3[3]));
            const float mu = s * (1.f / BW), var = fmaxf(s2 * (1.f / BW) - mu * mu, 0.f);
            mean[F.tid] = mu; rstd[F.tid] = 1.f / sqrtf(var + EPS);
        }
        __syncthreads();
#pragma unroll
        for (int rep = 0; rep < 2; ++rep) { const int w = F.tid + NTHR * rep, tp = w >> 4, ch0 = (w & 15) * 8, t = 2 * tp;
            const bf16* gp = PROJ + (size_t)(row0 + t) * PROJW + 9 * BW + g * 128 + ch0;
            float a0[8], a1[8]; unpack8(*(const u32x4*)gp, a0); unpack8(*(const u32x4*)(gp + PROJW), a1);
            const float mu0 = mean[t], rs0 = rstd[t], mu1 = mean[t + 1], rs1 = rstd[t + 1];
#pragma unroll
            for (int e = 0; e < 8; ++e) { const float lg_ = lng[g * 128 + ch0 + e], lb_ = lnb[g * 128 + ch0 + e];
                *(LAS unsigned*)(VT + (ch0 + e) * LDT + t) = pk2((gelu_tanh(a0[e]) - mu0) * rs0 * lg_ + lb_, (gelu_tanh(a1[e]) - mu1) * rs1 * lg_ + lb_); } }
#pragma unroll
        for (int rep = 0; rep < 4; ++rep) { const int w = F.tid + NTHR * rep, t = w >> 4, ch0 = (w & 15) * 8;
            const bf16* wsg = (const bf16*)((P.ws + F.z) + WS_W + (size_t)l * LW_STRIDE + LW_WS) + (size_t)g * 16384;
            *(LAS u32x4*)(WSL + t * LDT + ch0) = *(const u32x4*)(wsg + t * 128 + ch0); }
        __syncthreads();
        f32x4 acc[8];
#pragma unroll
        for (int n = 0; n < 8; ++n) acc[n] = (f32x4){0.f, 0.f, 0.f, 0.f};
        mma_nt<8>(acc, WSL + 16 * F.wave * LDT, LDT, VT, LDT, 128, F.lane);
        const int q = 16 * F.wave + fr; const float bias = P.in[I_CBS + F.z][((size_t)l * 4 + g) * 128 + q];
#pragma unroll
        for (int n = 0; n < 8; ++n) { const int ch = g * 128 + 16 * n + 4 * fq;
            const u32x2 gw = *(const u32x2*)(PROJ + (size_t)(row0 + q) * PROJW + 8 * BW + ch);
            u32x2 o; o.x = pk2(gelu_tanh(bflo(gw.x)) * (acc[n].x + bias), gelu_tanh(bfhi(gw.x)) * (acc[n].y + bias));
            o.y = pk2(gelu_tanh(bflo(gw.y)) * (acc[n].z + bias), gelu_tanh(bfhi(gw.y)) * (acc[n].w + bias));
            *(u32x2*)(O3 + (size_t)(row0 + q) * BW + ch) = o; }
    }
}
__device__ __forceinline__ void merge_phase(const Frame& F, const Args& P) {
    const unsigned char* G = (const unsigned char*)((P.ws + F.z) + WS_G); const bf16* Y = (const bf16*)((P.ws + F.z) + WS_YP); bf16* M = (bf16*)((P.ws + F.z) + WS_MRG);
#pragma unroll 2
    for (int idx = F.bid * NTHR + F.tid; idx < NR * 256; idx += F.G * NTHR) {
        const int row = idx >> 8, c8 = (idx & 255) * 8;
        float m[8];
#pragma unroll
        for (int e = 0; e < 8; ++e) m[e] = 0.f;
#pragma unroll
        for (int k = 0; k < 4; ++k) { float y[8]; const u32x2 gq = *(const u32x2*)(G + (size_t)row * 8192 + k * DM + c8); unpack8(*(const u32x4*)(Y + (size_t)row * 8192 + k * DM + c8), y);
#pragma unroll
            for (int e = 0; e < 4; ++e) { m[e] += (float)((gq.x >> (8 * e)) & 0xffu) * y[e]; m[4 + e] += (float)((gq.y >> (8 * e)) & 0xffu) * y[4 + e]; } }
#pragma unroll
        for (int e = 0; e < 8; ++e) m[e] *= (1.f / 255.f);
        *(u32x4*)(M + (size_t)row * DM + c8) = pack8(m);
    }
}
__device__ __forceinline__ void scan_phase(const Frame& F, const Args& P, int l) {
    if (F.tid < 16) {
        const float2* E = (const float2*)((P.ws + F.z) + WS_S5E); float2* XS = (float2*)((P.ws + F.z) + WS_S5XS);
        for (int idx = F.bid * 16 + F.tid; idx < 2 * 32 * 64; idx += F.G * 16) {
            const int gp = idx & 2047, dir = idx >> 11;
            const float2 al = ((const float2*)((P.ws + F.z) + WS_S5AL))[(l * 2 + dir) * 2048 + gp];
            float xr = 0.f, xi = 0.f;
#pragma unroll 1
            for (int s0 = 0; s0 < NCH; s0 += 33) {
                float2 e[33]; int o[33];
#pragma unroll
                for (int j = 0; j < 33; ++j) { const int c = dir ? bwd_chunk(s0 + j) : s0 + j; o[j] = (dir * NCH + c) * 2048 + gp; e[j] = E[o[j]]; }
#pragma unroll
                for (int j = 0; j < 33; ++j) { XS[o[j]] = make_float2(xr, xi); const float nr = al.x * xr - al.y * xi + e[j].x, ni = al.x * xi + al.y * xr + e[j].y; xr = nr; xi = ni; }
            }
        }
    }
    const float* KVT = (const float*)((P.ws + F.z) + WS_KVT); bf16* ST = (bf16*)((P.ws + F.z) + WS_ST);
    for (int idx = F.bid * NTHR + F.tid; idx < 2 * 4 * 16384; idx += F.G * NTHR) {
        const int e = idx & 16383, h = (idx >> 14) & 3, dir = idx >> 16;
        const float gch = exp2f(128.f * dec_lg(F, P, l, dir, h));
        float s = 0.f;
#pragma unroll 1
        for (int s0 = 0; s0 < NCH; s0 += 33) {
            float kv[33]; int o[33];
#pragma unroll
            for (int j = 0; j < 33; ++j) { const int c = dir ? bwd_chunk(s0 + j) : s0 + j; o[j] = ((dir * NCH + c) * 4 + h) * 16384 + e; kv[j] = KVT[o[j]]; }
#pragma unroll
            for (int j = 0; j < 33; ++j) { ST[o[j]] = (bf16)f2bf(s); s = gch * s + kv[j]; }
        }
    }
}
__device__ __forceinline__ void ret_out_phase(const Frame& F, const Args& P, int l, const int it) {
    LAS bf16* QS = (LAS bf16*)F.lds; LAS bf16* R1 = QS + 128 * LDT; LAS bf16* R2 = R1 + 128 * LDT;
    const bf16* PROJ = (const bf16*)((P.ws + F.z) + WS_PROJ); const bf16* ST = (const bf16*)((P.ws + F.z) + WS_ST); bf16* O0 = (bf16*)((P.ws + F.z) + WS_O);
    const int fr = F.lane & 15, fq = F.lane >> 4;
    {
        const int c = it >> 2, h = it & 3, row0 = c * 128;
        const float lgf = dec_lg(F, P, l, 0, h), lgb = dec_lg(F, P, l, 1, h);
        __syncthreads();
        stage_qk<false>(F, P, QS, row0, 0, h, 0.08838834764831845f);
#pragma unroll
        for (int rep = 0; rep < 4; ++rep) { const int w = F.tid + NTHR * rep, r = w >> 4, pc = (w & 15) * 8;
            *(LAS u32x4*)(R1 + r * LDT + pc) = *(const u32x4*)(ST + (((size_t)0 * NCH + c) * 4 + h) * 16384 + r * 128 + pc);
            *(LAS u32x4*)(R2 + r * LDT + pc) = *(const u32x4*)(ST + (((size_t)1 * NCH + c) * 4 + h) * 16384 + r * 128 + pc); }
        __syncthreads();
        f32x4 o[8], a2[8];
#pragma unroll
        for (int n = 0; n < 8; ++n) { o[n] = (f32x4){0.f, 0.f, 0.f, 0.f}; a2[n] = (f32x4){0.f, 0.f, 0.f, 0.f}; }
        const LAS bf16* qw = QS + 16 * F.wave * LDT;
        mma_nt<8>(o, qw, LDT, R1, LDT, 128, F.lane);
        mma_nt<8>(a2, qw, LDT, R2, LDT, 128, F.lane);
        const int i = 16 * F.wave + fr;
        { const float cf = exp2f(lgf * (float)(i + 1)), cb = exp2f(lgb * (float)(128 - i));
#pragma unroll
          for (int n = 0; n < 8; ++n) o[n] = o[n] * cf + a2[n] * cb; }
        __syncthreads();
        stage_qk<false>(F, P, R1, row0, 1, h, 1.f);
        stage_vt<0>(F, P, R2, R2, row0, h, 0.f, 0.f);
        __syncthreads();
#pragma unroll
        for (int n = 0; n < 8; ++n) a2[n] = (f32x4){0.f, 0.f, 0.f, 0.f};
        mma_nt<8>(a2, qw, LDT, R1, LDT, 128, F.lane);
#pragma unroll
        for (int n = 0; n < 8; ++n) { float sv[4];
#pragma unroll
            for (int r = 0; r < 4; ++r) { const int j = 16 * n + 4 * fq + r, d = i - j; const float dec = d >= 0 ? exp2f(lgf * (float)d) : exp2f(lgb * (float)(-d)); sv[r] = a2[n][r] * dec; }
            u32x2 w; w.x = pk2(sv[0], sv[1]); w.y = pk2(sv[2], sv[3]);
            *(LAS u32x2*)(QS + (16 * F.wave + fr) * LDT + 16 * n + 4 * fq) = w; }
        LDS_WAIT();
        mma_nt<8>(o, qw, LDT, R2, LDT, 128, F.lane);
        float s = 0.f;
#pragma unroll
        for (int n = 0; n < 8; ++n) s += (o[n].x + o[n].y) + (o[n].z + o[n].w);
        s += __shfl_xor(s, 16); s += __shfl_xor(s, 32);
        const float mu = s * (1.f / 128.f); float s2 = 0.f;
#pragma unroll
        for (int n = 0; n < 8; ++n) { o[n] = o[n] - mu; s2 += (o[n].x * o[n].x + o[n].y * o[n].y) + (o[n].z * o[n].z + o[n].w * o[n].w); }
        s2 += __shfl_xor(s2, 16); s2 += __shfl_xor(s2, 32);
        const float rs = 1.f / sqrtf(s2 * (1.f / 128.f) + EPS);
#pragma unroll
        for (int n = 0; n < 8; ++n) { const int col = h * 128 + 16 * n + 4 * fq;
            const u32x2 gw = *(const u32x2*)(PROJ + (size_t)(row0 + i) * PROJW + 3 * BW + col);
            u32x2 w; w.x = pk2(o[n].x * rs * silu_fast(bflo(gw.x)), o[n].y * rs * silu_fast(bfhi(gw.x))); w.y = pk2(o[n].z * rs * silu_fast(bflo(gw.y)), o[n].w * rs * silu_fast(bfhi(gw.y)));
            *(u32x2*)(O0 + (size_t)(row0 + i) * BW + col) = w; }
    }
}

template <int DIR, bool P1>
__device__ __forceinline__ void s5_p2_dir(const Frame& F, const Args& P, int l, int g, int c, LAS float* BUb, LAS bf16* XBh, const bf16x8 (&ua)[8], const bf16x8 (&cfr)[4], f32x4 (&yacc)[8]) {
    const int lane = F.lane, fr = lane & 15, fq = lane >> 4;
    const bf16* bw = (const bf16*)((P.ws + F.z) + WS_S5BW) + ((size_t)((l * 2 + DIR) * 32 + g) * 128 + fr) * 32 + 8 * fq;
    bf16x8 bfr[8];
#pragma unroll
    for (int nt = 0; nt < 8; ++nt) bfr[nt] = *(const bf16x8*)(bw + nt * 16 * 32);
    const float2 ab = ((const float2*)((P.ws + F.z) + WS_S5AB))[((l * 2 + DIR) * 32 + g) * 64 + lane];
    f32x2 x = (f32x2){0.f, 0.f};
    if (!P1) { const float2 x0 = ((const float2*)((P.ws + F.z) + WS_S5XS))[((size_t)DIR * NCH + c) * 2048 + g * 64 + lane]; x = (f32x2){x0.x, x0.y}; }
    const f32x2 a2 = (f32x2){ab.x, ab.x}, n2 = (f32x2){-ab.y, ab.y};
#pragma unroll
    for (int bs = 0; bs < 8; ++bs) {
        const int b = DIR ? 7 - bs : bs;
        f32x4 d[8];
#pragma unroll
        for (int nt = 0; nt < 8; ++nt) d[nt] = __builtin_amdgcn_mfma_f32_16x16x32_bf16(ua[b], bfr[nt], (f32x4){0.f, 0.f, 0.f, 0.f}, 0, 0, 0);
        __builtin_amdgcn_sched_barrier(0); asm volatile("s_nop 15" ::: "memory"); __builtin_amdgcn_sched_barrier(0);
#pragma unroll
        for (int nt = 0; nt < 8; ++nt)
#pragma unroll
            for (int r = 0; r < 4; ++r) BUb[(4 * fq + r) * S5_BUS + 16 * nt + fr] = d[nt][r];
        LDS_WAIT();
        f32x2 bu[16];
#pragma unroll
        for (int s = 0; s < 16; ++s) bu[s] = *(const LAS f32x2*)(BUb + (DIR ? 15 - s : s) * S5_BUS + 2 * lane);
        LDS_WAIT();
#pragma unroll
        for (int s = 0; s < 16; ++s) { const int tl = DIR ? 15 - s : s;
            const f32x2 t = a2 * x + bu[s]; x = n2 * __builtin_shufflevector(x, x, 1, 0) + t;
            if (!P1) *(LAS unsigned*)(XBh + tl * S5_XS + 2 * lane) = pk2(x[0], x[1]); }
        LDS_WAIT();
        if (!P1) {
#pragma unroll
        for (int ks = 0; ks < 4; ++ks) { const bf16x8 xa = *(const LAS bf16x8*)(XBh + fr * S5_XS + 32 * ks + 8 * fq);
            yacc[b] = __builtin_amdgcn_mfma_f32_16x16x32_bf16(cfr[ks], xa, yacc[b], 0, 0, 0); }
        }
        LDS_WAIT();
    }
    if (P1) ((float2*)((P.ws + F.z) + WS_S5E))[((size_t)(DIR * NCH + c) * 32 + g) * 64 + lane] = make_float2(x[0], x[1]);
}
__device__ __forceinline__ void s5_pass1_fast(const Frame& F, const Args& P, int l, const int jb) {
    LAS float* BUb = (LAS float*)(F.lds + F.wave * S5_LDS); LAS bf16* XBh = (LAS bf16*)(BUb + 16 * S5_BUS);
    const bf16* PROJ = (const bf16*)((P.ws + F.z) + WS_PROJ);
    const int lane = F.lane, fr = lane & 15, fq = lane >> 4;
    __syncthreads();
    { const int it = jb * 8 + F.wave;
        const int g = it & 31, c = it >> 5;
        const bf16* ub = PROJ + (size_t)(c * 128 + fr) * PROJW + 4 * BW + g * 16 + 8 * (fq & 1);
        bf16x8 ua[8];
#pragma unroll
        for (int m = 0; m < 8; ++m) ua[m] = *(const bf16x8*)(ub + (size_t)m * 16 * PROJW);
        bf16x8 cfr[4];
#pragma unroll
        for (int ks = 0; ks < 4; ++ks) cfr[ks] = ua[ks];
        f32x4 yacc[8];
#pragma unroll
        for (int b = 0; b < 8; ++b) yacc[b] = (f32x4){0.f, 0.f, 0.f, 0.f};
        s5_p2_dir<0, true>(F, P, l, g, c, BUb, XBh, ua, cfr, yacc);
        s5_p2_dir<1, true>(F, P, l, g, c, BUb, XBh, ua, cfr, yacc);
    }
}
__device__ __forceinline__ void s5_pass2(const Frame& F, const Args& P, int l, const int jb) {
    LAS float* BUb = (LAS float*)(F.lds + F.wave * S5_LDS); LAS bf16* XBh = (LAS bf16*)(BUb + 16 * S5_BUS);
    const bf16* PROJ = (const bf16*)((P.ws + F.z) + WS_PROJ); bf16* S5Y = (bf16*)((P.ws + F.z) + WS_S5Y);
    const int lane = F.lane, fr = lane & 15, fq = lane >> 4;
    __syncthreads();
    { const int it = jb * 8 + F.wave;
        const int g = it & 31, c = it >> 5;
        const bf16* ub = PROJ + (size_t)(c * 128 + fr) * PROJW + 4 * BW + g * 16 + 8 * (fq & 1);
        bf16x8 ua[8];
#pragma unroll
        for (int m = 0; m < 8; ++m) ua[m] = *(const bf16x8*)(ub + (size_t)m * 16 * PROJW);
        const bf16* cw = (const bf16*)((P.ws + F.z) + WS_S5CW) + ((size_t)(l * 32 + g) * 16 + fr) * 128 + 8 * fq;
        bf16x8 cfr[4];
#pragma unroll
        for (int ks = 0; ks < 4; ++ks) cfr[ks] = *(const bf16x8*)(cw + 32 * ks);
        f32x4 yacc[8];
#pragma unroll
        for (int b = 0; b < 8; ++b) yacc[b] = (f32x4){0.f, 0.f, 0.f, 0.f};
        s5_p2_dir<0, false>(F, P, l, g, c, BUb, XBh, ua, cfr, yacc);
        s5_p2_dir<1, false>(F, P, l, g, c, BUb, XBh, ua, cfr, yacc);
        const f32x4 dd = *(const f32x4*)(P.in[I_S5D + F.z] + (size_t)l * BW + g * 16 + 4 * fq);
#pragma unroll
        for (int b = 0; b < 8; ++b) { const int t = 16 * b + fr;
            const u32x2 uw = *(const u32x2*)(PROJ + (size_t)(c * 128 + t) * PROJW + 4 * BW + g * 16 + 4 * fq);
            u32x2 w; w.x = pk2(gelu_tanh(yacc[b].x + dd.x * bflo(uw.x)), gelu_tanh(yacc[b].y + dd.y * bfhi(uw.x))); w.y = pk2(gelu_tanh(yacc[b].z + dd.z * bflo(uw.y)), gelu_tanh(yacc[b].w + dd.w * bfhi(uw.y)));
            *(u32x2*)(S5Y + (size_t)(c * 128 + t) * BW + g * 16 + 4 * fq) = w; }
    }
}

__device__ __forceinline__ void m1_phase(const Frame& F, const Args& P, int l) {
    constexpr int NB = NCH * 4;
    for (int k = 0; k * F.G < 3 * NB; ++k) {
        const int idx = k * F.G + (F.bid + 64 * k) % F.G;
        if (idx < NB) { const Frame Fi = relaunder(F); gmlp_phase(Fi, P, l, idx); }
        else if (idx < 2 * NB) { const Frame Fi = relaunder(F); ret_kv_phase(Fi, P, l, idx - NB); }
        else if (idx < 3 * NB) { const Frame Fi = relaunder(F); s5_pass1_fast(Fi, P, l, idx - 2 * NB); }
    }
    { const Frame Fi = relaunder(F); conv_phase(Fi, P, l, Fi.bid, Fi.G); }
}
__device__ __forceinline__ void m1_phase_b(const Frame& F, const Args& P, int l) {
    constexpr int NB = NCH * 4; const int goff = (l + 1 < DEPTH) ? 0 : 8;
    for (int k = 0; k < 3; ++k) {
        const int idx = k * 256 + (F.bid + 64 * k) % 256;
        if (idx < NB) { for (int rr = 0; rr < PREPS(52); ++rr) { const Frame Fi = relaunder(F); ret_kv_phase(Fi, P, l, idx); } }
        else if (idx < NB + 240) { for (int rr = 0; rr < PREPS(51); ++rr) { const Frame Fi = relaunder(F); gmlp_phase(Fi, P, l, idx - NB + goff); } }
        else { for (int rr = 0; rr < PREPS(53); ++rr) { const Frame Fi = relaunder(F); s5_pass1_fast(Fi, P, l, idx - 240 - NB); } }
    }
}
__device__ __forceinline__ void m3_phase_b(const Frame& F, const Args& P, int l) {
    const bool last = !(l + 1 < DEPTH); const int skip = last ? 8 : 0, NB = NCH * 4 - skip, tot = 2 * NB + (last ? 0 : 24);
    for (int k = 0; k * 256 < tot; ++k) {
        const int idx = k * 256 + (F.bid + 64 * k) % 256;
        if (idx < NB) { for (int rr = 0; rr < PREPS(54); ++rr) { const Frame Fi = relaunder(F); ret_out_phase(Fi, P, l, idx + skip); } }
        else if (idx < 2 * NB) { for (int rr = 0; rr < PREPS(55); ++rr) { const Frame Fi = relaunder(F); s5_pass2(Fi, P, l, idx - NB + skip); } }
        else if (idx < tot) { const Frame Fi = relaunder(F); gmlp_phase(Fi, P, l, 240 + idx - 2 * NB); }
    }
    if (last) { __syncthreads(); const Frame Fc = relaunder(F); convert_tiles(Fc, P, l, CT_L3B, CT_W2, Fc.gw, Fc.NGW); }
    if (!last) {
        const int b = F.bid;
        if (b < 128 || b >= 168) { const Frame Fi = relaunder(F); conv_phase(Fi, P, l, b < 128 ? b : b - 40, 216);
            __syncthreads(); const Frame Fc = relaunder(F); convert_tiles(Fc, P, l, CT_C, CT_END, (Fc.bid < 128 ? Fc.bid : Fc.bid - 40) * NWAVES + Fc.wave, 216 * NWAVES); }
    }
}
__device__ __forceinline__ void glu_extra_b(const Frame& F, const Args& P, int l) {
    if (F.bid >= 66 && F.bid < 82) { const Frame Fi = relaunder(F); gmlp_phase(Fi, P, l, 248 + Fi.bid - 66); }
    else if (F.bid >= 82) { const Frame Fi = relaunder(F); conv_phase(Fi, P, l, Fi.bid - 82, 174); }
}
__device__ __forceinline__ void m3_phase(const Frame& F, const Args& P, int l) {
    const int skip = (l + 1 < DEPTH) ? 0 : 8, NB = NCH * 4 - skip;
    for (int k = 0; k * F.G < 2 * NB; ++k) {
        const int idx = k * F.G + (F.bid + 64 * k) % F.G;
        if (idx < NB) { const Frame Fi = relaunder(F); ret_out_phase(Fi, P, l, idx + skip); }
        else if (idx < 2 * NB) { const Frame Fi = relaunder(F); s5_pass2(Fi, P, l, idx - NB + skip); }
    }
}
constexpr int NSTEP = 12, NPHASE = 2 + DEPTH * NSTEP + 1;
#ifndef PROBE_KIND
#define PROBE_KIND -1
#endif
#ifdef EXP_NOSPLIT
#define NPART(x) 0
#else
#define NPART(x) (x)
#endif
#define REPS(k) ((PROBE_KIND == (k)) ? 2 : 1)
__global__ void __launch_bounds__(NTHR, 2) mega(Args P) {
    extern __shared__ __attribute__((aligned(16))) unsigned char lds_raw[];
    Frame F0;
    F0.lds = (LAS unsigned char*)lds_raw;
    F0.tid = 0; F0.lane = 0; F0.wave = __builtin_amdgcn_readfirstlane((int)threadIdx.x >> 6);
    F0.G = gridDim.x; F0.bid = blockIdx.x; F0.gw = F0.bid * NWAVES + F0.wave; F0.NGW = F0.G * NWAVES; F0.z = 0;
    volatile LAS unsigned* MISC = (volatile LAS unsigned*)(F0.lds + MISC_OFF);
    if (threadIdx.x < 16) MISC[threadIdx.x] = 0u;
    __syncthreads();
    XcdBarrier bar = xcd_barrier_post((unsigned*)(P.ws + WS_CTL) + 4096, MISC + 8);
    const int lo = P.ph_lo, hi = P.ph_hi;
#define IN(k) (lo <= (k) && (k) < hi)
#define SEAM(k) do { if ((k) + 1 < hi) { for (int rb_ = 0; rb_ < REPS(40); ++rb_) { XcdBarrier b2 = bar; asm volatile("" : "+s"(b2.bar)); xcd_barrier(b2); } } } while (0)
    if (IN(0)) { for (int r = 0; r < REPS(0); ++r) { const Frame F = relaunder(F0); prologue_a(F, P); SEAM(0); } }
    if (IN(1)) { const Frame F = relaunder(F0); prologue_b(F, P); SEAM(1); }
    for (int l = 0; l < DEPTH; ++l) {
        const int pb = 2 + l * NSTEP;
        if (IN(pb + 0)) { for (int r = 0; r < REPS(1); ++r) { const Frame F = relaunder(F0); norm_phase(F, P, l, P.in[I_N1G + F.z] + (size_t)l * DM, 0, 1, NPART(l > 0 ? 11 : 0), (const float*)(P.ws + F.z + WS_MOD) + (size_t)(l > 0 ? l - 1 : 0) * 2 * 12288 + 12288 + 5 * DM, l == 0 ? (const void*)(P.in[I_X + F.z] - (size_t)CTXL * DM) : (const void*)(P.ws + F.z + WS_X), l == 0 ? 1 : 0, l == 0 ? (const void*)P.in[I_CTX + F.z] : (const void*)(P.ws + F.z + WS_X), l == 0 ? 1 : 0); SEAM(pb + 0); } }
        if (IN(pb + 1)) for (int r = 0; r < REPS(6); ++r) {
            const Frame F = relaunder(F0); unsigned char* ws = P.ws + F.z; unsigned char* lw = ws + WS_W + (size_t)l * LW_STRIDE;
            pg8::Gemm g{(const bf16*)(ws + WS_H), (const bf16*)(lw + LW_WIN), NR, PROJW + 8192, DM}; pg8::StaticOrder S; S.init(NR, PROJW + 8192, DM, F.G, F.bid);
#ifdef EXP_G1SPLIT
            { pg8::Gemm g1{(const bf16*)(ws + WS_H), (const bf16*)(lw + LW_WIN), NR, PROJW, DM}; pg8::StaticOrder S1; S1.init(NR, PROJW, DM, F.G, F.bid);
              EpiG1 E1{(bf16*)(ws + WS_PROJ), (bf16*)(ws + WS_G), P.in[I_BMERGE + F.z] + (size_t)l * 8192, 0, (float*)(ws + WS_GST)};
              pg8::gemm_phase<EpiG1, pg8::StaticOrder, true, true>(F.lds, g1, S1, E1, F.tid); }
            __syncthreads();
            { pg8::Gemm g2{(const bf16*)(ws + WS_H), (const bf16*)(lw + LW_WM), NR, 8192, DM}; pg8::StaticOrder S2; S2.init(NR, 8192, DM, F.G, F.bid);
              EpiG1 E2{(bf16*)(ws + WS_PROJ), (bf16*)(ws + WS_G), P.in[I_BMERGE + F.z] + (size_t)l * 8192, 20, (float*)(ws + WS_GST)};
              pg8::gemm_phase<EpiG1, pg8::StaticOrder, true, true>(F.lds, g2, S2, E2, F.tid); }
#else
            EpiG1 E{(bf16*)(ws + WS_PROJ), (bf16*)(ws + WS_G), P.in[I_BMERGE + F.z] + (size_t)l * 8192, 0, (float*)(ws + WS_GST)};
            pg8::gemm_phase<EpiG1, pg8::StaticOrder, true, true>(F.lds, g, S, E, F.tid);
#endif
            SHADOW(180, 0, l < DEPTH - 1 ? CT_R0 : CT_L3A);
            SEAM(pb + 1); }
        if (IN(pb + 2)) for (int r = 0; r < REPS(2); ++r) { const Frame F = relaunder(F0); if (F.G == 256) m1_phase_b(F, P, l); else m1_phase(F, P, l); SEAM(pb + 2); }
        if (IN(pb + 3)) for (int r = 0; r < REPS(3); ++r) { const Frame F = relaunder(F0); scan_phase(F, P, l); SEAM(pb + 3); }
        if (IN(pb + 4)) for (int r = 0; r < REPS(4); ++r) { const Frame F = relaunder(F0); if (F.G == 256) m3_phase_b(F, P, l); else m3_phase(F, P, l); SEAM(pb + 4); }
        if (IN(pb + 5)) for (int r = 0; r < REPS(9); ++r) {
            const Frame F = relaunder(F0); unsigned char* ws = P.ws + F.z; unsigned char* lw = ws + WS_W + (size_t)l * LW_STRIDE;
            pg8::Gemm g{(const bf16*)(ws + WS_S5Y), (const bf16*)(lw + LW_WGLU), NR, BW, BW}; pg8::StaticOrder S; S.init(NR, BW, BW, F.G, F.bid);
            EpiGlu E{(const bf16*)(ws + WS_S5Y), (bf16*)(ws + WS_O) + (size_t)1 * NR * BW};
            pg8::gemm_phase<EpiGlu, pg8::StaticOrder, true, true>(F.lds, g, S, E, F.tid);
            if (l < DEPTH - 1) SHADOW(66, CT_R0, CT_R1);
            else if (F.G == 256) { const Frame Fg = relaunder(F0); glu_extra_b(Fg, P, l); SHADOW(82, CT_L3A, CT_L3B); }
            SEAM(pb + 5); }
        if (IN(pb + 6)) for (int r = 0; r < REPS(7); ++r) {
            const Frame F = relaunder(F0); unsigned char* ws = P.ws + F.z; unsigned char* lw = ws + WS_W + (size_t)l * LW_STRIDE;
            pg8::Gemm g{(const bf16*)(ws + WS_O), (const bf16*)(lw + LW_WB), 4 * NR, 4 * DM, BW}; YOrder S; S.init(F.G, F.bid, l + 1 < DEPTH ? 33 : 32);
            EpiY E{(bf16*)(ws + WS_YP)};
            pg8::gemm_phase<EpiY, YOrder, true, true>(F.lds, g, S, E, F.tid);
            if (l < DEPTH - 1) SHADOW(32, CT_R1, CT_R2);
            SEAM(pb + 6); }
        if (IN(pb + 7)) for (int r = 0; r < REPS(8); ++r) { const Frame F = relaunder(F0); merge_phase(F, P); SEAM(pb + 7); }
        if (IN(pb + 8)) for (int r = 0; r < REPS(10); ++r) {
            const Frame F = relaunder(F0); unsigned char* ws = P.ws + F.z; unsigned char* lw = ws + WS_W + (size_t)l * LW_STRIDE;
            const float* MOD = (const float*)(ws + WS_MOD) + (size_t)l * 2 * 12288;
            pg8::Gemm g{(const bf16*)(ws + WS_MRG), (const bf16*)(lw + LW_WO), NR, DM, DM}; SplitOrder S{F.G, F.bid, DM / 64, 4, 8, l < DEPTH - 1 ? 1 : 0};
            EpiRes E{(bf16*)(ws + WS_X), MOD + 2 * DM, (float*)(ws + WS_PART), (REPS(10) == 2 && r == 0) ? 1 : 0, l == 0 ? (const void*)(P.in[I_X + F.z] - (size_t)CTXL * DM) : (const void*)(ws + WS_X), l == 0 ? 1 : 0};
            pg8::gemm_phase<EpiRes, SplitOrder, true, true>(F.lds, g, S, E, F.tid);
            if (l < DEPTH - 1) SHADOW(32, CT_R2, CT_R3);
            SEAM(pb + 8); }
        if (IN(pb + 9)) { for (int r = 0; r < REPS(1); ++r) { const Frame F = relaunder(F0); norm_phase(F, P, l, P.in[I_N2G + F.z] + (size_t)l * DM, 3, 4, NPART(l < DEPTH - 1 ? 4 : 0), (const float*)(P.ws + F.z + WS_MOD) + (size_t)l * 2 * 12288 + 12288 + 2 * DM, (const void*)(P.ws + F.z + WS_X), 0, l == 0 ? (const void*)P.in[I_CTX + F.z] : (const void*)(P.ws + F.z + WS_X), l == 0 ? 1 : 0); SEAM(pb + 9); } }
        if (IN(pb + 10)) for (int r = 0; r < REPS(5); ++r) {
            const Frame F = relaunder(F0); unsigned char* ws = P.ws + F.z; unsigned char* lw = ws + WS_W + (size_t)l * LW_STRIDE;
            pg8::Gemm g{(const bf16*)(ws + WS_H), (const bf16*)(lw + LW_W13), NR, 2 * DFF, DM}; pg8::StaticOrder S; S.init(NR, 2 * DFF, DM, F.G, F.bid);
            EpiFfn1 E{(bf16*)(ws + WS_T)};
            pg8::gemm_phase<EpiFfn1, pg8::StaticOrder, true, true>(F.lds, g, S, E, F.tid);
            if (l < DEPTH - 1) SHADOW(172, CT_R3, CT_R4); else SHADOW(172, CT_W2, CT_WIN);
            SEAM(pb + 10); }
        if (IN(pb + 11)) for (int r = 0; r < REPS(11); ++r) {
            const Frame F = relaunder(F0); unsigned char* ws = P.ws + F.z; unsigned char* lw = ws + WS_W + (size_t)l * LW_STRIDE;
            const float* MOD = (const float*)(ws + WS_MOD) + (size_t)l * 2 * 12288;
            pg8::Gemm g{(const bf16*)(ws + WS_T), (const bf16*)(lw + LW_W2), NR, DM, DFF}; SplitOrder S{F.G, F.bid, DFF / 64, 11, 8, l < DEPTH - 1 ? 1 : 0};
            EpiRes E{(bf16*)(ws + WS_X), MOD + 5 * DM, (float*)(ws + WS_PART), (REPS(11) == 2 && r == 0) ? 1 : 0, (const void*)(ws + WS_X), 0};
            pg8::gemm_phase<EpiRes, SplitOrder, true, true>(F.lds, g, S, E, F.tid);
            if (l < DEPTH - 1) SHADOW(88, CT_R4, CT_C);
            SEAM(pb + 11); }
    }
    if (IN(NPHASE - 1)) { const Frame F = relaunder(F0); final_norm(F, P); }
#undef IN
#undef SEAM
}

#ifndef N_LAUNCH_MODE
#define N_LAUNCH_MODE 1
#endif
extern "C" void kernel_launch(void* const* d_in, const int* in_sizes, int n_in, void* d_out, int out_size, void* d_ws, size_t ws_size, hipStream_t stream) {
    static int grid = 0;
    if (grid == 0) {
        if (n_in != N_IN || out_size != SEQ * DM || ws_size < WS_END) { fprintf(stderr, "kernel_launch: unexpected shapes n_in %d out %d ws %zu (need %zu)\n", n_in, out_size, ws_size, (size_t)WS_END); grid = -1; return; }
        int dev = 0, cus = 0;
        if (hipGetDevice(&dev) != hipSuccess || hipDeviceGetAttribute(&cus, hipDeviceAttributeMultiprocessorCount, dev) != hipSuccess) { grid = -1; return; }
        if (hipFuncSetAttribute((const void*)mega, hipFuncAttributeMaxDynamicSharedMemorySize, LDS_BYTES) != hipSuccess) { fprintf(stderr, "kernel_launch: hipFuncSetAttribute failed\n"); grid = -1; return; }
        int per_cu = 0;
        if (hipOccupancyMaxActiveBlocksPerMultiprocessor(&per_cu, (const void*)mega, NTHR, LDS_BYTES) != hipSuccess || per_cu < 1) fprintf(stderr, "kernel_launch: occupancy query says %d\n", per_cu);
        (void)hipGetLastError();
        grid = cus;
    }
    if (grid < 0) return;
    (void)hipMemsetAsync((char*)d_ws + WS_CTL, 0, CTL_ZERO, stream);
    Args a{};
    for (int i = 0; i < N_IN; ++i) a.in[i] = (const float*)d_in[i];
    a.out = (float*)d_out; a.ws = (unsigned char*)d_ws;
#if N_LAUNCH_MODE == 1
    a.ph_lo = 0; a.ph_hi = NPHASE;
    hipLaunchKernelGGL(mega, dim3(grid), dim3(NTHR), LDS_BYTES, stream, a);
#else
    for (int s = 0; s < NPHASE; ++s) { a.ph_lo = s; a.ph_hi = s + 1; hipLaunchKernelGGL(mega, dim3(grid), dim3(NTHR), LDS_BYTES, stream, a); }
#endif
}
```

Baseline: 5.321 ms.

## Run merge-gate projection GEMM in FP8 with scaled MFMA

The 8192-wide merge-gate part of the combined input projection is split into its own GEMM that runs on e4m3 FP8 operands through v_mfma_scale_f32_16x16x128_f8f6f4. The first norm phase also writes an FP8 copy of the normalized activations. The next layer's merge weights are transposed and quantized to FP8 with a 64x prescale, and the gate epilogue divides that scale back out. The aim is to roughly double matrix throughput on one of the largest GEMMs. In exchange it lowers gate-logit precision, adds an FP8 activation buffer, and replaces the single fused projection GEMM with two back-to-back GEMMs.

```diff
diff --git a/kernel.hip b/kernel.hip
--- a/kernel.hip
+++ b/kernel.hip
@@ -8,6 +8,7 @@
 typedef short bf16x8 __attribute__((ext_vector_type(8)));
 typedef float f32x4 __attribute__((ext_vector_type(4)));
 typedef unsigned u32x4 __attribute__((ext_vector_type(4)));
+typedef int i32x4 __attribute__((ext_vector_type(4))); typedef int i32x8 __attribute__((ext_vector_type(8)));
 constexpr int BM = 256, BK = 64, HALF = 128, HTB = HALF * BK * 2  , STAGE_BYTES = 8 * HTB, NXCD = 8, WGM = 3;
 
 __host__ __device__ __forceinline__ int lds_byte(int r, int c) { const int st = (r >> 4) * 2 + (c >> 5), rr = r & 15, cc = c & 31, ob = rr * 64 + cc * 2; return st * 1024 + (ob ^ (((ob >> 9) & 1) << 5)); }
@@ -33,7 +34,7 @@
 typedef float f32x2_cv __attribute__((ext_vector_type(2))); typedef __bf16 bf16x2_cv __attribute__((ext_vector_type(2)));
 __device__ __forceinline__ unsigned cvt_pk_bf16(float lo, float hi) { f32x2_cv v = {lo, hi}; bf16x2_cv b = __builtin_convertvector(v, bf16x2_cv); return __builtin_bit_cast(unsigned, b); }
 typedef float f32x2 __attribute__((ext_vector_type(2)));
-template <class Epi, class Sched, bool ALIGN_EPI = false, bool SP2 = false>
+template <class Epi, class Sched, bool ALIGN_EPI = false, bool SP2 = false, bool F8 = false>
 __device__ __forceinline__ void gemm_phase(PG8_LAS unsigned char* lds, const Gemm g, const Sched& S, const Epi& E, const int tid_in) {
     int tid_l = tid_in; asm volatile("" : "+v"(tid_l));
     const int tid = tid_l, wid = __builtin_amdgcn_readfirstlane(tid >> 6), lane = tid & 63, wr = wid >> 2, wc = wid & 3, fr = lane & 15, fq = lane >> 4;
@@ -55,10 +56,16 @@
 #define PG8_LDB(dst, b, h) do { _Pragma("unroll") for (int n = 0; n < 2; ++n) _Pragma("unroll") for (int k = 0; k < 2; ++k) dst[n][k] = *(const PG8_LAS bf16x8*)(lds + PG8_SB(b, h) + boff + n * 2048 + k * 1024); } while (0)
 #define PG8_MMA(ai, bj, At, Bt) do { __builtin_amdgcn_s_setprio(1); _Pragma("unroll") for (int m = 0; m < 4; ++m) _Pragma("unroll") for (int n = 0; n < 2; ++n) _Pragma("unroll") for (int k = 0; k < 2; ++k) \
         acc[ai][bj][m][n] = __builtin_amdgcn_mfma_f32_16x16x32_bf16(Bt[n][k], At[m][k], acc[ai][bj][m][n], 0, 0, 0); __builtin_amdgcn_s_setprio(0); } while (0)
+#define PG8_MMA8(ai, bj, At, Bt) do { __builtin_amdgcn_s_setprio(1); _Pragma("unroll") for (int m = 0; m < 4; ++m) _Pragma("unroll") for (int n = 0; n < 2; ++n) { \
+        const i32x4 a0_ = __builtin_bit_cast(i32x4, At[m][0]), a1_ = __builtin_bit_cast(i32x4, At[m][1]), b0_ = __builtin_bit_cast(i32x4, Bt[n][0]), b1_ = __builtin_bit_cast(i32x4, Bt[n][1]); \
+        const i32x8 a8_ = __builtin_shufflevector(a0_, a1_, 0, 1, 2, 3, 4, 5, 6, 7), b8_ = __builtin_shufflevector(b0_, b1_, 0, 1, 2, 3, 4, 5, 6, 7); \
+        asm volatile("v_mfma_scale_f32_16x16x128_f8f6f4 %0, %1, %2, %0, %3, %3 op_sel_hi:[0,0,0]" : "+v"(acc[ai][bj][m][n]) : "v"(b8_), "v"(a8_), "v"(sc8_)); } __builtin_amdgcn_s_setprio(0); } while (0)
+#define PG8_MM(ai, bj, At, Bt) do { if constexpr (F8) PG8_MMA8(ai, bj, At, Bt); else PG8_MMA(ai, bj, At, Bt); } while (0)
 #define PG8_WAIT_V(n) asm volatile("s_waitcnt vmcnt(" #n ")" ::: "memory")
 #define PG8_WAIT_L(n) asm volatile("s_waitcnt lgkmcnt(" #n ")" ::: "memory")
 #define PG8_BAR __builtin_amdgcn_s_barrier()
 #define PG8_SCHED __builtin_amdgcn_sched_barrier(0)
+    int sc8_ = 0x7f7f7f7f; asm volatile("" : "+v"(sc8_));
     Unit cur, nxt; int ui = 0;
     if (!S.next(0, cur)) return;
     f32x4 acc[2][2][4][2];
@@ -98,30 +105,30 @@
             if (last && has_next) S.a_ready(nxt);
             if constexpr (SP2) {
             PG8_LDB(B0, 0, 0); PG8_LDB(B1, 0, 1); PG8_SCHED; PG8_LDA(At, 0, 0); PG8_STAGE(PG8_SA(1, 1), a1 + hstep, voffA);
-            PG8_WAIT_V(8); PG8_WAIT_L(0); PG8_BAR; PG8_MMA(0, 0, At, B0); PG8_MMA(0, 1, At, B1); PG8_BAR; PG8_SCHED;
+            PG8_WAIT_V(8); PG8_WAIT_L(0); PG8_BAR; PG8_MM(0, 0, At, B0); PG8_MM(0, 1, At, B1); PG8_BAR; PG8_SCHED;
             PG8_LDA(At, 0, 1); PG8_STAGE(PG8_SB(0, 0), b2, voffB); PG8_STAGE(PG8_SB(0, 1), b2 + hstep, voffB); PG8_STAGE(PG8_SA(0, 0), a2, voffA);
-            PG8_WAIT_V(8); PG8_WAIT_L(0); PG8_BAR; PG8_MMA(1, 0, At, B0); PG8_MMA(1, 1, At, B1); PG8_BAR; PG8_SCHED;
+            PG8_WAIT_V(8); PG8_WAIT_L(0); PG8_BAR; PG8_MM(1, 0, At, B0); PG8_MM(1, 1, At, B1); PG8_BAR; PG8_SCHED;
             PG8_LDB(B0, 1, 0); PG8_LDB(B1, 1, 1); PG8_SCHED; PG8_LDA(At, 1, 0); PG8_STAGE(PG8_SA(0, 1), a2 + hstep, voffA);
-            PG8_WAIT_V(8); PG8_WAIT_L(0); PG8_BAR; PG8_MMA(0, 0, At, B0); PG8_MMA(0, 1, At, B1); PG8_BAR; PG8_SCHED;
+            PG8_WAIT_V(8); PG8_WAIT_L(0); PG8_BAR; PG8_MM(0, 0, At, B0); PG8_MM(0, 1, At, B1); PG8_BAR; PG8_SCHED;
             PG8_LDA(At, 1, 1); PG8_STAGE(PG8_SB(1, 0), b3, voffB); PG8_STAGE(PG8_SB(1, 1), b3 + hstep, voffB); PG8_STAGE(PG8_SA(1, 0), a3, voffA);
-            PG8_WAIT_V(8); PG8_WAIT_L(0); PG8_BAR; PG8_MMA(1, 0, At, B0); PG8_MMA(1, 1, At, B1); PG8_BAR; PG8_SCHED;
+            PG8_WAIT_V(8); PG8_WAIT_L(0); PG8_BAR; PG8_MM(1, 0, At, B0); PG8_MM(1, 1, At, B1); PG8_BAR; PG8_SCHED;
             } else {
             PG8_LDB(B0, 0, 0); PG8_SCHED; PG8_LDA(At, 0, 0); PG8_STAGE(PG8_SA(1, 1), a1 + hstep, voffA);
-            PG8_WAIT_L(8); PG8_BAR; PG8_WAIT_L(0); PG8_MMA(0, 0, At, B0); PG8_BAR; PG8_SCHED;
+            PG8_WAIT_L(8); PG8_BAR; PG8_WAIT_L(0); PG8_MM(0, 0, At, B0); PG8_BAR; PG8_SCHED;
             PG8_LDB(B1, 0, 1); PG8_STAGE(PG8_SB(0, 0), b2, voffB);
-            PG8_BAR; PG8_WAIT_L(0); PG8_MMA(0, 1, At, B1); PG8_BAR;
+            PG8_BAR; PG8_WAIT_L(0); PG8_MM(0, 1, At, B1); PG8_BAR;
             PG8_LDA(At, 0, 1); PG8_STAGE(PG8_SA(0, 0), a2, voffA);
-            PG8_BAR; PG8_WAIT_L(0); PG8_MMA(1, 0, At, B0); PG8_BAR; PG8_SCHED;
+            PG8_BAR; PG8_WAIT_L(0); PG8_MM(1, 0, At, B0); PG8_BAR; PG8_SCHED;
             PG8_STAGE(PG8_SB(0, 1), b2 + hstep, voffB);
-            PG8_WAIT_V(6); PG8_BAR; PG8_MMA(1, 1, At, B1); PG8_BAR;
+            PG8_WAIT_V(6); PG8_BAR; PG8_MM(1, 1, At, B1); PG8_BAR;
             PG8_LDB(B0, 1, 0); PG8_SCHED; PG8_LDA(At, 1, 0); PG8_STAGE(PG8_SA(0, 1), a2 + hstep, voffA);
-            PG8_WAIT_L(8); PG8_BAR; PG8_WAIT_L(0); PG8_MMA(0, 0, At, B0); PG8_BAR; PG8_SCHED;
+            PG8_WAIT_L(8); PG8_BAR; PG8_WAIT_L(0); PG8_MM(0, 0, At, B0); PG8_BAR; PG8_SCHED;
             PG8_LDB(B1, 1, 1); PG8_STAGE(PG8_SB(1, 0), b3, voffB);
-            PG8_BAR; PG8_WAIT_L(0); PG8_MMA(0, 1, At, B1); PG8_BAR;
+            PG8_BAR; PG8_WAIT_L(0); PG8_MM(0, 1, At, B1); PG8_BAR;
             PG8_LDA(At, 1, 1); PG8_STAGE(PG8_SA(1, 0), a3, voffA);
-            PG8_BAR; PG8_WAIT_L(0); PG8_MMA(1, 0, At, B0); PG8_BAR; PG8_SCHED;
+            PG8_BAR; PG8_WAIT_L(0); PG8_MM(1, 0, At, B0); PG8_BAR; PG8_SCHED;
             PG8_STAGE(PG8_SB(1, 1), b3 + hstep, voffB);
-            PG8_WAIT_V(6); PG8_BAR; PG8_MMA(1, 1, At, B1); PG8_BAR;
+            PG8_WAIT_V(6); PG8_BAR; PG8_MM(1, 1, At, B1); PG8_BAR;
             }
         }
         if constexpr (ALIGN_EPI) { if (wr == 0) PG8_BAR; }
@@ -148,6 +155,8 @@
 #undef PG8_LDA
 #undef PG8_LDB
 #undef PG8_MMA
+#undef PG8_MMA8
+#undef PG8_MM
 #undef PG8_WAIT_V
 #undef PG8_WAIT_L
 #undef PG8_BAR
@@ -270,7 +279,8 @@
 constexpr size_t WS_S5CW = WS_S5BW + (size_t)4 * 2 * 32 * 128 * 32 * 2;
 constexpr size_t WS_S5BB = WS_S5CW + (size_t)4 * 32 * 16 * 128 * 2;
 constexpr size_t WS_GST = WS_S5BB + (size_t)4 * 2 * 32 * 64 * 16 * 8;
-constexpr size_t WS_END = WS_GST + (size_t)NR * 8 * 8;
+constexpr size_t WS_H8 = WS_GST + (size_t)NR * 8 * 8;
+constexpr size_t WS_END = WS_H8 + (size_t)NR * DM;
 
 constexpr int MISC_OFF = 143360, LDS_BYTES = 147456;
 
@@ -350,6 +360,26 @@
     }
 }
 
+__device__ __forceinline__ unsigned pk_e4m3(float a, float b, float c, float d) { int w = __builtin_amdgcn_cvt_pk_fp8_f32(a, b, 0, false); w = __builtin_amdgcn_cvt_pk_fp8_f32(c, d, w, true); return (unsigned)w; }
+__device__ __forceinline__ void transpose8(const Frame& F, const float* src, size_t ldsrc, int K, int N, unsigned char* dst, int ld_dst, float scale, int lo, int hi, int wid, int nw) {
+    LAS unsigned char* t = (LAS unsigned char*)(F.lds + F.wave * 16384);
+    const int nblk = N / 64, lane = F.lane, q = lane >> 4, n4 = 4 * (lane & 15);
+    for (int it = lo + wid; it < hi; it += nw) {
+        const int kb = it / nblk, nb = it % nblk, k0 = 64 * kb, n0 = 64 * nb;
+        const float* sp = src + (size_t)(k0 + 16 * q) * ldsrc + n0 + n4;
+        f32x4 v[16];
+#pragma unroll
+        for (int r = 0; r < 16; ++r) v[r] = *(const f32x4*)(sp + (size_t)r * ldsrc) * scale;
+#pragma unroll
+        for (int j = 0; j < 4; ++j) { u32x4 w;
+            w.x = pk_e4m3(v[0][j], v[1][j], v[2][j], v[3][j]); w.y = pk_e4m3(v[4][j], v[5][j], v[6][j], v[7][j]); w.z = pk_e4m3(v[8][j], v[9][j], v[10][j], v[11][j]); w.w = pk_e4m3(v[12][j], v[13][j], v[14][j], v[15][j]);
+            *(LAS u32x4*)(t + (n4 + j) * 80 + 16 * q) = w; }
+        LDS_WAIT();
+#pragma unroll
+        for (int c = 0; c < 4; ++c) *(u32x4*)(dst + (size_t)(n0 + lane) * ld_dst + k0 + 16 * c) = *(const LAS u32x4*)(t + lane * 80 + 16 * c);
+        LDS_WAIT();
+    }
+}
 constexpr int CT_WB = 0, CT_WO = CT_WB + 4 * 8 * 32, CT_W1 = CT_WO + 32 * 32, CT_W3 = CT_W1 + 32 * 88, CT_W2 = CT_W3 + 32 * 88, CT_WIN = CT_W2 + 88 * 32, CT_WM = CT_WIN + 32 * 80, CT_WG = CT_WM + 32 * 128, CT_END = CT_WG + 64;
 __device__ __forceinline__ void convert_tiles(const Frame& F, const Args& P, int l, int a, int b, int wid, int nw) {
 #define CT_SEG(off, cnt, call) do { const int lo_ = (a > (off) ? a : (off)) - (off), hi_ = (b < (off) + (cnt) ? b : (off) + (cnt)) - (off); if (lo_ < hi_) { const int lo = lo_, hi = hi_; call; } } while (0)
@@ -366,7 +396,7 @@
     if (l + 1 < DEPTH && b > CT_WIN) {
         const int l1 = l + 1; unsigned char* lw = (P.ws + F.z) + WS_W + (size_t)l1 * LW_STRIDE;
         CT_SEG(CT_WIN, 32 * 80, transpose2(F, P.in[I_WIN + F.z] + (size_t)l1 * DM * PROJW, PROJW, DM, PROJW, (bf16*)(lw + LW_WIN), DM, RowId{}, lo, hi, wid, nw));
-        CT_SEG(CT_WM, 32 * 128, transpose2(F, P.in[I_WMERGE + F.z] + (size_t)l1 * DM * 8192, 8192, DM, 8192, (bf16*)(lw + LW_WM), DM, RowId{}, lo, hi, wid, nw));
+        CT_SEG(CT_WM, 32 * 128, transpose8(F, P.in[I_WMERGE + F.z] + (size_t)l1 * DM * 8192, 8192, DM, 8192, lw + LW_WM, DM, 64.f, lo, hi, wid, nw));
         CT_SEG(CT_WG, 64, transpose2(F, P.in[I_WGLU + F.z] + (size_t)l1 * BW * BW, BW, BW, BW, (bf16*)(lw + LW_WGLU), BW, RowId{}, lo, hi, wid, nw));
     }
 #undef CT_SEG
@@ -488,16 +518,16 @@
         for (int j = 0; j < 8; ++j) { v[j].x = __uint_as_float(w[j].x << 16); v[j].y = __uint_as_float(w[j].x & 0xffff0000u); v[j].z = __uint_as_float(w[j].y << 16); v[j].w = __uint_as_float(w[j].y & 0xffff0000u); }
     }
 }
-__device__ __forceinline__ void norm_phase(const Frame& F, const Args& P, int l, const float* gvec, int ish, int isc, int npart, const float* gate_ctx, const void* rd_lat, int lat_f32, const void* rd_ctx, int ctx_f32) {
+__device__ __forceinline__ void norm_phase(const Frame& F, const Args& P, int l, const float* gvec, int ish, int isc, int npart, const float* gate_ctx, const void* rd_lat, int lat_f32, const void* rd_ctx, int ctx_f32, unsigned char* H8) {
     LAS float* ga = (LAS float*)F.lds; LAS float* sh = ga + 2 * DM;
     LAS float* gc = sh + 2 * DM;
-    f32x4 vn[8];
-    if (F.gw < NR) { if (F.gw < CTXL) load_row(vn, rd_ctx, ctx_f32, F.gw, F.lane); else load_row(vn, rd_lat, lat_f32, F.gw, F.lane); }
     if (npart > 0) for (int i = F.tid; i < DM; i += NTHR) gc[i] = gate_ctx[i];
     const float* MOD = (const float*)((P.ws + F.z) + WS_MOD) + (size_t)l * 2 * 12288;
     for (int i = F.tid; i < 2 * DM; i += NTHR) { const int s = i / DM, c = i % DM; ga[i] = gvec[c] * (1.f + MOD[s * 12288 + isc * DM + c]); sh[i] = MOD[s * 12288 + ish * DM + c]; }
     __syncthreads();
     bf16* X = (bf16*)((P.ws + F.z) + WS_X); bf16* H = (bf16*)((P.ws + F.z) + WS_H); const float* PART = (const float*)((P.ws + F.z) + WS_PART);
+    f32x4 vn[8];
+    if (F.gw < NR) { if (F.gw < CTXL) load_row(vn, rd_ctx, ctx_f32, F.gw, F.lane); else load_row(vn, rd_lat, lat_f32, F.gw, F.lane); }
     for (int row = F.gw; row < NR; row += F.NGW) {
         const int s = row < CTXL ? 1 : 0;
         f32x4 v[8]; float ss = 0.f;
@@ -521,7 +551,9 @@
         u32x2* o = (u32x2*)(H + (size_t)row * DM) + F.lane;
 #pragma unroll
         for (int j = 0; j < 8; ++j) { const f32x4 g4 = *(const LAS f32x4*)(ga + s * DM + 4 * F.lane + 256 * j), s4 = *(const LAS f32x4*)(sh + s * DM + 4 * F.lane + 256 * j);
-            u32x2 w; w.x = pk2(v[j].x * rstd * g4.x + s4.x, v[j].y * rstd * g4.y + s4.y); w.y = pk2(v[j].z * rstd * g4.z + s4.z, v[j].w * rstd * g4.w + s4.w); o[64 * j] = w; }
+            const f32x4 y = v[j] * rstd * g4 + s4;
+            u32x2 w; w.x = pk2(y.x, y.y); w.y = pk2(y.z, y.w); o[64 * j] = w;
+            if (H8 != nullptr) ((unsigned*)(H8 + (size_t)row * DM))[F.lane + 64 * j] = pk_e4m3(y.x, y.y, y.z, y.w); }
     }
 }
 __device__ __forceinline__ void final_norm(const Frame& F, const Args& P) {
@@ -546,7 +578,7 @@
 __device__ __forceinline__ unsigned q8(float g) { return (unsigned)(g * 255.f + 0.5f); }
 struct EpiG1 {
     static constexpr bool PERM = true, AFTER_DRAIN = false;
-    bf16* PROJ; bf16* G; const float* bias; int pn_off; float* GST;
+    bf16* PROJ; bf16* G; const float* bias; int pn_off; float* GST; float gsc;
     __device__ __forceinline__ void operator()(const f32x4 (&acc)[2][2][4][2], const Unit& u0, int wr, int wc, int fr, int fq) const {
         Unit u = u0; u.pn += pn_off;
         const int row0 = u.pm * 256 + wr * 64 + fr;
@@ -586,7 +618,7 @@
 #pragma unroll
                 for (int m = 0; m < 4; ++m) { unsigned char* rowp = (unsigned char*)G + (size_t)(row0 + ai * 128 + m * 16) * 8192 + col0;
 #pragma unroll
-                    for (int bj = 0; bj < 2; ++bj) { const f32x4 g0 = sig4_t(acc[ai][bj][m][0] * -1.4426950408889634f + bv[bj][0]) * 255.f + 0.5f, g1 = sig4_t(acc[ai][bj][m][1] * -1.4426950408889634f + bv[bj][1]) * 255.f + 0.5f;
+                    for (int bj = 0; bj < 2; ++bj) { const f32x4 g0 = sig4_t(acc[ai][bj][m][0] * gsc + bv[bj][0]) * 255.f + 0.5f, g1 = sig4_t(acc[ai][bj][m][1] * gsc + bv[bj][1]) * 255.f + 0.5f;
                         u32x2 w; w.x = (unsigned)g0[0] | ((unsigned)g0[1] << 8) | ((unsigned)g0[2] << 16) | ((unsigned)g0[3] << 24);
                         w.y = (unsigned)g1[0] | ((unsigned)g1[1] << 8) | ((unsigned)g1[2] << 16) | ((unsigned)g1[3] << 24);
                         *(u32x2*)(rowp + bj * 128) = w; } }
@@ -1164,23 +1196,17 @@
     if (IN(1)) { const Frame F = relaunder(F0); prologue_b(F, P); SEAM(1); }
     for (int l = 0; l < DEPTH; ++l) {
         const int pb = 2 + l * NSTEP;
-        if (IN(pb + 0)) { for (int r = 0; r < REPS(1); ++r) { const Frame F = relaunder(F0); norm_phase(F, P, l, P.in[I_N1G + F.z] + (size_t)l * DM, 0, 1, NPART(l > 0 ? 11 : 0), (const float*)(P.ws + F.z + WS_MOD) + (size_t)(l > 0 ? l - 1 : 0) * 2 * 12288 + 12288 + 5 * DM, l == 0 ? (const void*)(P.in[I_X + F.z] - (size_t)CTXL * DM) : (const void*)(P.ws + F.z + WS_X), l == 0 ? 1 : 0, l == 0 ? (const void*)P.in[I_CTX + F.z] : (const void*)(P.ws + F.z + WS_X), l == 0 ? 1 : 0); SEAM(pb + 0); } }
+        if (IN(pb + 0)) { for (int r = 0; r < REPS(1); ++r) { const Frame F = relaunder(F0); norm_phase(F, P, l, P.in[I_N1G + F.z] + (size_t)l * DM, 0, 1, NPART(l > 0 ? 11 : 0), (const float*)(P.ws + F.z + WS_MOD) + (size_t)(l > 0 ? l - 1 : 0) * 2 * 12288 + 12288 + 5 * DM, l == 0 ? (const void*)(P.in[I_X + F.z] - (size_t)CTXL * DM) : (const void*)(P.ws + F.z + WS_X), l == 0 ? 1 : 0, l == 0 ? (const void*)P.in[I_CTX + F.z] : (const void*)(P.ws + F.z + WS_X), l == 0 ? 1 : 0, P.ws + F.z + WS_H8); SEAM(pb + 0); } }
         if (IN(pb + 1)) for (int r = 0; r < REPS(6); ++r) {
             const Frame F = relaunder(F0); unsigned char* ws = P.ws + F.z; unsigned char* lw = ws + WS_W + (size_t)l * LW_STRIDE;
-            pg8::Gemm g{(const bf16*)(ws + WS_H), (const bf16*)(lw + LW_WIN), NR, PROJW + 8192, DM}; pg8::StaticOrder S; S.init(NR, PROJW + 8192, DM, F.G, F.bid);
-#ifdef EXP_G1SPLIT
             { pg8::Gemm g1{(const bf16*)(ws + WS_H), (const bf16*)(lw + LW_WIN), NR, PROJW, DM}; pg8::StaticOrder S1; S1.init(NR, PROJW, DM, F.G, F.bid);
-              EpiG1 E1{(bf16*)(ws + WS_PROJ), (bf16*)(ws + WS_G), P.in[I_BMERGE + F.z] + (size_t)l * 8192, 0, (float*)(ws + WS_GST)};
+              EpiG1 E1{(bf16*)(ws + WS_PROJ), (bf16*)(ws + WS_G), P.in[I_BMERGE + F.z] + (size_t)l * 8192, 0, (float*)(ws + WS_GST), -1.4426950408889634f};
               pg8::gemm_phase<EpiG1, pg8::StaticOrder, true, true>(F.lds, g1, S1, E1, F.tid); }
-            __syncthreads();
-            { pg8::Gemm g2{(const bf16*)(ws + WS_H), (const bf16*)(lw + LW_WM), NR, 8192, DM}; pg8::StaticOrder S2; S2.init(NR, 8192, DM, F.G, F.bid);
-              EpiG1 E2{(bf16*)(ws + WS_PROJ), (bf16*)(ws + WS_G), P.in[I_BMERGE + F.z] + (size_t)l * 8192, 20, (float*)(ws + WS_GST)};
-              pg8::gemm_phase<EpiG1, pg8::StaticOrder, true, true>(F.lds, g2, S2, E2, F.tid); }
-#else
-            EpiG1 E{(bf16*)(ws + WS_PROJ), (bf16*)(ws + WS_G), P.in[I_BMERGE + F.z] + (size_t)l * 8192, 0, (float*)(ws + WS_GST)};
-            pg8::gemm_phase<EpiG1, pg8::StaticOrder, true, true>(F.lds, g, S, E, F.tid);
-#endif
-            SHADOW(180, 0, l < DEPTH - 1 ? CT_R0 : CT_L3A);
+            { const Frame F2 = relaunder(F0); unsigned char* ws2 = P.ws + F2.z; unsigned char* lw2 = ws2 + WS_W + (size_t)l * LW_STRIDE;
+              pg8::Gemm g2{(const bf16*)(ws2 + WS_H8), (const bf16*)(lw2 + LW_WM), NR, 8192, DM / 2}; pg8::StaticOrder S2; S2.init(NR, 8192, DM / 2, F2.G, F2.bid);
+              EpiG1 E2{(bf16*)(ws2 + WS_PROJ), (bf16*)(ws2 + WS_G), P.in[I_BMERGE + F2.z] + (size_t)l * 8192, 20, (float*)(ws2 + WS_GST), -1.4426950408889634f / 64.f};
+              pg8::gemm_phase<EpiG1, pg8::StaticOrder, true, true, true>(F2.lds, g2, S2, E2, F2.tid); }
+            SHADOW(148, 0, l < DEPTH - 1 ? CT_R0 : CT_L3A);
             SEAM(pb + 1); }
         if (IN(pb + 2)) for (int r = 0; r < REPS(2); ++r) { const Frame F = relaunder(F0); if (F.G == 256) m1_phase_b(F, P, l); else m1_phase(F, P, l); SEAM(pb + 2); }
         if (IN(pb + 3)) for (int r = 0; r < REPS(3); ++r) { const Frame F = relaunder(F0); scan_phase(F, P, l); SEAM(pb + 3); }
@@ -1209,7 +1235,7 @@
             pg8::gemm_phase<EpiRes, SplitOrder, true, true>(F.lds, g, S, E, F.tid);
             if (l < DEPTH - 1) SHADOW(32, CT_R2, CT_R3);
             SEAM(pb + 8); }
-        if (IN(pb + 9)) { for (int r = 0; r < REPS(1); ++r) { const Frame F = relaunder(F0); norm_phase(F, P, l, P.in[I_N2G + F.z] + (size_t)l * DM, 3, 4, NPART(l < DEPTH - 1 ? 4 : 0), (const float*)(P.ws + F.z + WS_MOD) + (size_t)l * 2 * 12288 + 12288 + 2 * DM, (const void*)(P.ws + F.z + WS_X), 0, l == 0 ? (const void*)P.in[I_CTX + F.z] : (const void*)(P.ws + F.z + WS_X), l == 0 ? 1 : 0); SEAM(pb + 9); } }
+        if (IN(pb + 9)) { for (int r = 0; r < REPS(1); ++r) { const Frame F = relaunder(F0); norm_phase(F, P, l, P.in[I_N2G + F.z] + (size_t)l * DM, 3, 4, NPART(l < DEPTH - 1 ? 4 : 0), (const float*)(P.ws + F.z + WS_MOD) + (size_t)l * 2 * 12288 + 12288 + 2 * DM, (const void*)(P.ws + F.z + WS_X), 0, l == 0 ? (const void*)P.in[I_CTX + F.z] : (const void*)(P.ws + F.z + WS_X), l == 0 ? 1 : 0, nullptr); SEAM(pb + 9); } }
         if (IN(pb + 10)) for (int r = 0; r < REPS(5); ++r) {
             const Frame F = relaunder(F0); unsigned char* ws = P.ws + F.z; unsigned char* lw = ws + WS_W + (size_t)l * LW_STRIDE;
             pg8::Gemm g{(const bf16*)(ws + WS_H), (const bf16*)(lw + LW_W13), NR, 2 * DFF, DM}; pg8::StaticOrder S; S.init(NR, 2 * DFF, DM, F.G, F.bid);
```

Result: faster. 5.037 ms (-5.3%).
